# Kernel tuning notes

Hardware: AMD Instinct MI355X
Metric: run time of the kernel (lower is better)

## Reference

```python
"""Two-layer hybrid bidirectional encoder trunk with parallel head groups.

Each layer:
  proj = x @ W_in  (one combined input projection, columns partitioned among 4 head groups)
  group A: multi-head latent attention (low-rank q / kv latents, decoupled shared rotary key), dense bidirectional,
           swept over 128-query blocks
  group B: short gated convolution  B * dwconv3(C * h)
  group C: Conformer convolution module  GLU -> dwconv31 -> LayerNorm(channels) -> swish
  group D: windowed grouped-query attention (|i-j| <= 128) with per-head sink logit, banded 128-blocks, rotary
  mix = concat(A, B, C, D) @ W_out          (W_out rows double as every group's final pointwise projection)
  x = LayerNorm(alpha * x + mix)            (DeepNorm post-norm)
  x = LayerNorm(alpha * x + ExpertChoiceMoE(x))

Inputs: x (BATCH, SEQ, D_MODEL) float32, positions (BATCH, SEQ) int32, per-layer weights stacked on a leading DEPTH axis.
Output: (BATCH, SEQ, D_MODEL).
"""
import jax, jax.numpy as jnp
from jax import lax
import numpy as np

D_MODEL = 1024
BATCH = 8
SEQ = 4096
DEPTH = 2

MLA_HEADS = 4
MLA_Q_RANK = 256
MLA_KV_RANK = 128
MLA_NOPE = 64
MLA_ROPE = 32
MLA_V = 64
MLA_Q_BLOCK = 128
SC_WIDTH = 256
SC_KERNEL = 3
CF_WIDTH = 256
CF_KERNEL = 31
GQ_HEADS = 4
GQ_KV_HEADS = 2
GQ_HEAD_DIM = 64
WINDOW = 128
BLOCK = 128
ROPE_THETA = 10000.0
N_EXPERTS = 16
EXPERT_FF = 1024
EC_CAPACITY_FACTOR = 2
LN_EPS = 1e-5
RMS_EPS = 1e-6
DEEPNORM_ALPHA = (2 * DEPTH) ** 0.25
DEEPNORM_BETA = (8 * DEPTH) ** -0.25
NEG_INF = -1e30

IN_SPLITS = (MLA_Q_RANK, MLA_KV_RANK, MLA_ROPE,
             SC_WIDTH, SC_WIDTH, SC_WIDTH,
             CF_WIDTH, CF_WIDTH,
             GQ_HEADS * GQ_HEAD_DIM, GQ_KV_HEADS * GQ_HEAD_DIM, GQ_KV_HEADS * GQ_HEAD_DIM)
D_IN = sum(IN_SPLITS)
D_MIX = MLA_HEADS * MLA_V + SC_WIDTH + CF_WIDTH + GQ_HEADS * GQ_HEAD_DIM


def layer_norm(x, g, b):
    xf = x.astype(jnp.float32)
    mu = jnp.mean(xf, axis=-1, keepdims=True)
    var = jnp.mean(jnp.square(xf - mu), axis=-1, keepdims=True)
    y = (xf - mu) * lax.rsqrt(var + LN_EPS) * g.astype(jnp.float32) + b.astype(jnp.float32)
    return y.astype(x.dtype)


def rms_norm(x, g):
    xf = x.astype(jnp.float32)
    y = xf * lax.rsqrt(jnp.mean(jnp.square(xf), axis=-1, keepdims=True) + RMS_EPS) * g.astype(jnp.float32)
    return y.astype(x.dtype)


def rope_cos_sin(positions, dim):
    inv = 1.0 / (ROPE_THETA ** (jnp.arange(0, dim, 2, dtype=jnp.float32) / dim))
    ang = positions.astype(jnp.float32)[..., None] * inv
    return jnp.cos(ang), jnp.sin(ang)


def apply_rope(x, cos, sin):
    xf = x.astype(jnp.float32)
    x1, x2 = jnp.split(xf, 2, axis=-1)
    c = cos[:, :, None, :]
    s = sin[:, :, None, :]
    return jnp.concatenate([x1 * c - x2 * s, x2 * c + x1 * s], axis=-1).astype(x.dtype)


def depthwise_conv(x, w):
    k = w.shape[0]
    c = x.shape[-1]
    return lax.conv_general_dilated(
        x, w[:, None, :].astype(x.dtype), window_strides=(1,),
        padding=[(k // 2, k // 2)], dimension_numbers=('NWC', 'WIO', 'NWC'),
        feature_group_count=c)


def mla_attention(q_lat, kv_lat, k_rope, q_norm_g, w_uq, kv_norm_g, w_ukv, cos, sin):
    b, s, _ = q_lat.shape
    h = MLA_HEADS
    dqk = MLA_NOPE + MLA_ROPE
    q = (rms_norm(q_lat, q_norm_g) @ w_uq).reshape(b, s, h, dqk)
    q = jnp.concatenate([q[..., :MLA_NOPE], apply_rope(q[..., MLA_NOPE:], cos, sin)], axis=-1)
    kv = (rms_norm(kv_lat, kv_norm_g) @ w_ukv).reshape(b, s, h, MLA_NOPE + MLA_V)
    k_nope, v = kv[..., :MLA_NOPE], kv[..., MLA_NOPE:]
    k_pe = apply_rope(k_rope[:, :, None, :], cos, sin)
    k = jnp.concatenate([k_nope, jnp.broadcast_to(k_pe, (b, s, h, MLA_ROPE))], axis=-1)
    scale = dqk ** -0.5
    nb = s // MLA_Q_BLOCK
    q_blocks = q.reshape(b, nb, MLA_Q_BLOCK, h, dqk).transpose(1, 0, 2, 3, 4)

    def attend(qb):
        sc = jnp.einsum('bqhd,bkhd->bhqk', qb, k).astype(jnp.float32) * scale
        p = jax.nn.softmax(sc, axis=-1).astype(v.dtype)
        return jnp.einsum('bhqk,bkhd->bqhd', p, v)

    o = lax.map(attend, q_blocks)
    return o.transpose(1, 0, 2, 3, 4).reshape(b, s, h * MLA_V)


def window_gqa(q, k, v, sink, cos, sin):
    b, s, _ = q.shape
    h, kvh, d = GQ_HEADS, GQ_KV_HEADS, GQ_HEAD_DIM
    g = h // kvh
    nb = s // BLOCK
    q = apply_rope(q.reshape(b, s, h, d), cos, sin).reshape(b, nb, BLOCK, kvh, g, d)
    k = apply_rope(k.reshape(b, s, kvh, d), cos, sin)
    v = v.reshape(b, s, kvh, d)
    pad = ((0, 0), (BLOCK, BLOCK), (0, 0), (0, 0))
    kp = jnp.pad(k, pad).reshape(b, nb + 2, BLOCK, kvh, d)
    vp = jnp.pad(v, pad).reshape(b, nb + 2, BLOCK, kvh, d)
    kb = jnp.concatenate([kp[:, :-2], kp[:, 1:-1], kp[:, 2:]], axis=2)
    vb = jnp.concatenate([vp[:, :-2], vp[:, 1:-1], vp[:, 2:]], axis=2)
    sc = jnp.einsum('bnqkgd,bnjkd->bnkgqj', q, kb).astype(jnp.float32) * (d ** -0.5)
    blk = jnp.arange(nb)[:, None]
    q_pos = blk * BLOCK + jnp.arange(BLOCK)[None, :]
    k_pos = (blk - 1) * BLOCK + jnp.arange(3 * BLOCK)[None, :]
    valid = ((jnp.abs(q_pos[:, :, None] - k_pos[:, None, :]) <= WINDOW)
             & (k_pos[:, None, :] >= 0) & (k_pos[:, None, :] < s))
    sc = jnp.where(valid[None, :, None, None], sc, NEG_INF)
    sink_l = jnp.broadcast_to(sink.astype(jnp.float32).reshape(kvh, g, 1, 1), sc.shape[:-1] + (1,))
    p = jax.nn.softmax(jnp.concatenate([sc, sink_l], axis=-1), axis=-1)[..., :-1].astype(v.dtype)
    o = jnp.einsum('bnkgqj,bnjkd->bnqkgd', p, vb)
    return o.reshape(b, s, h * d)


def conformer_conv(a, gate, w_dw, b_dw, g_n, b_n):
    u = a * jax.nn.sigmoid(gate)
    u = depthwise_conv(u, w_dw) + b_dw.astype(u.dtype)
    return jax.nn.silu(layer_norm(u, g_n, b_n))


def expert_choice_moe(x, w_router, b_router, w_gate, w_up, w_down):
    b, s, d = x.shape
    cap = EC_CAPACITY_FACTOR * s // N_EXPERTS
    logits = (x @ w_router).astype(jnp.float32) + b_router.astype(jnp.float32)
    aff = jax.nn.softmax(logits, axis=-1)
    gates, idx = lax.top_k(aff.transpose(0, 2, 1), cap)
    xs = jax.vmap(lambda xb, ib: xb[ib])(x, idx)
    hid = jax.nn.silu(jnp.einsum('becd,edf->becf', xs, w_gate)) * jnp.einsum('becd,edf->becf', xs, w_up)
    o = jnp.einsum('becf,efd->becd', hid, w_down) * gates[..., None].astype(x.dtype)
    y = jax.vmap(lambda ib, ob: jnp.zeros((s, d), ob.dtype).at[ib.reshape(-1)].add(ob.reshape(-1, d)))(idx, o)
    return y


def _normal(k, shape, scale):
    return jax.random.normal(k, shape, jnp.float32) * scale


def setup_inputs(seed: int = 0) -> dict:
    key = jax.random.key(seed)
    ks = jax.random.split(key, 24)
    L = DEPTH
    x = jax.random.normal(ks[0], (BATCH, SEQ, D_MODEL), jnp.float32)
    offset = jax.random.randint(ks[1], (BATCH, 1), 0, 1024, dtype=jnp.int32)
    positions = (offset + jnp.arange(SEQ, dtype=jnp.int32)[None, :]).astype(jnp.int32)
    return {
        "x": x,
        "positions": positions,
        "w_in": _normal(ks[2], (L, D_MODEL, D_IN), D_MODEL ** -0.5),
        "q_norm_g": 1.0 + _normal(ks[3], (L, MLA_Q_RANK), 0.02),
        "w_uq": _normal(ks[4], (L, MLA_Q_RANK, MLA_HEADS * (MLA_NOPE + MLA_ROPE)), MLA_Q_RANK ** -0.5),
        "kv_norm_g": 1.0 + _normal(ks[5], (L, MLA_KV_RANK), 0.02),
        "w_ukv": _normal(ks[6], (L, MLA_KV_RANK, MLA_HEADS * (MLA_NOPE + MLA_V)), MLA_KV_RANK ** -0.5),
        "sconv_w": _normal(ks[7], (L, SC_KERNEL, SC_WIDTH), SC_KERNEL ** -0.5),
        "cconv_w": _normal(ks[8], (L, CF_KERNEL, CF_WIDTH), CF_KERNEL ** -0.5),
        "cconv_b": _normal(ks[9], (L, CF_WIDTH), 0.02),
        "cnorm_g": 1.0 + _normal(ks[10], (L, CF_WIDTH), 0.02),
        "cnorm_b": _normal(ks[11], (L, CF_WIDTH), 0.02),
        "sink": _normal(ks[12], (L, GQ_HEADS), 0.5),
        "w_out": _normal(ks[13], (L, D_MIX, D_MODEL), DEEPNORM_BETA * D_MIX ** -0.5),
        "ln1_g": 1.0 + _normal(ks[14], (L, D_MODEL), 0.02),
        "ln1_b": _normal(ks[15], (L, D_MODEL), 0.02),
        "w_router": _normal(ks[16], (L, D_MODEL, N_EXPERTS), D_MODEL ** -0.5),
        "b_router": _normal(ks[17], (L, N_EXPERTS), 0.01),
        "w_gate": _normal(ks[18], (L, N_EXPERTS, D_MODEL, EXPERT_FF), D_MODEL ** -0.5),
        "w_up": _normal(ks[19], (L, N_EXPERTS, D_MODEL, EXPERT_FF), D_MODEL ** -0.5),
        "w_down": _normal(ks[20], (L, N_EXPERTS, EXPERT_FF, D_MODEL), DEEPNORM_BETA * EXPERT_FF ** -0.5),
        "ln2_g": 1.0 + _normal(ks[21], (L, D_MODEL), 0.02),
        "ln2_b": _normal(ks[22], (L, D_MODEL), 0.02),
    }


def reference(x, positions, w_in, q_norm_g, w_uq, kv_norm_g, w_ukv, sconv_w, cconv_w, cconv_b,
              cnorm_g, cnorm_b, sink, w_out, ln1_g, ln1_b, w_router, b_router, w_gate, w_up,
              w_down, ln2_g, ln2_b):
    cos_a, sin_a = rope_cos_sin(positions, MLA_ROPE)
    cos_d, sin_d = rope_cos_sin(positions, GQ_HEAD_DIM)
    split_points = np.cumsum(IN_SPLITS)[:-1].tolist()
    for l in range(DEPTH):
        proj = x @ w_in[l]
        (q_lat, kv_lat, k_rope, sc_b, sc_c, sc_h, cf_a, cf_g,
         gq_q, gq_k, gq_v) = jnp.split(proj, split_points, axis=-1)
        y_a = mla_attention(q_lat, kv_lat, k_rope, q_norm_g[l], w_uq[l], kv_norm_g[l], w_ukv[l], cos_a, sin_a)
        y_b = sc_b * depthwise_conv(sc_c * sc_h, sconv_w[l])
        y_c = conformer_conv(cf_a, cf_g, cconv_w[l], cconv_b[l], cnorm_g[l], cnorm_b[l])
        y_d = window_gqa(gq_q, gq_k, gq_v, sink[l], cos_d, sin_d)
        mix = jnp.concatenate([y_a, y_b, y_c, y_d], axis=-1) @ w_out[l]
        x = layer_norm(DEEPNORM_ALPHA * x + mix, ln1_g[l], ln1_b[l])
        moe = expert_choice_moe(x, w_router[l], b_router[l], w_gate[l], w_up[l], w_down[l])
        x = layer_norm(DEEPNORM_ALPHA * x + moe, ln2_g[l], ln2_b[l])
    return x
```

## Files before the change

kernel.hip:

```cpp
#include <hip/hip_runtime.h>
#include <hip/hip_cooperative_groups.h>
#include <cstdio>
#include <cstdint>
namespace cg = cooperative_groups;


#define LAS __attribute__((address_space(3)))
typedef unsigned short bf16_t;
typedef short bf16x8 __attribute__((ext_vector_type(8)));
typedef short s16x4 __attribute__((ext_vector_type(4)));
typedef float f32x2 __attribute__((ext_vector_type(2)));
typedef float f32x4 __attribute__((ext_vector_type(4)));
typedef float f32x16 __attribute__((ext_vector_type(16)));
typedef unsigned u32x2 __attribute__((ext_vector_type(2)));
typedef unsigned u32x4 __attribute__((ext_vector_type(4)));
typedef __bf16 bf16x2_t __attribute__((ext_vector_type(2)));
typedef int v4i_t __attribute__((ext_vector_type(4)));
typedef int v8i_t __attribute__((ext_vector_type(8)));

constexpr int NB = 8, SEQ = 4096, DM = 1024, NTOK = NB * SEQ, DEPTH = 2;
constexpr int DIN = 2208, NPROJ = 2304;
constexpr int NE = 16, FF = 1024, CAP = 512, EROWS = NB * CAP;
constexpr float LN_EPS = 1e-5f, RMS_EPS = 1e-6f, ALPHA = 1.41421356237309515f;
constexpr float LOG2E = 1.4426950408889634f;
constexpr int PC_QLAT = 0, PC_KVLAT = 256, PC_KROPE = 384, PC_SCB = 512, PC_SCC = 768, PC_SCH = 1024, PC_CFA = 1280, PC_CFG = 1536, PC_GQQ = 1792, PC_GQK = 2048, PC_GQV = 2176;
constexpr int SC_QLAT = 0, SC_KVLAT = 256, SC_KROPE = 384, SC_SCB = 416, SC_SCC = 672, SC_SCH = 928, SC_CFA = 1184, SC_CFG = 1440, SC_GQQ = 1696, SC_GQK = 1952, SC_GQV = 2080;

constexpr size_t MiB = 1u << 20;
constexpr size_t WS_CTL = 0;
constexpr size_t WS_COSA = 1 * MiB, WS_SINA = 3 * MiB;
constexpr size_t WS_COSD = 5 * MiB, WS_SIND = 9 * MiB;
constexpr size_t WS_SSQQ = 13 * MiB, WS_SSQKV = 13 * MiB + 512 * 1024;
constexpr size_t WS_AFF = 14 * MiB;
constexpr size_t WS_SLOT = 17 * MiB;
constexpr size_t WS_WIN = 20 * MiB;
constexpr size_t WS_WUQ = 25 * MiB;
constexpr size_t WS_WUKV = 25 * MiB + 512 * 1024;
constexpr size_t WS_WOUT = 26 * MiB;
constexpr size_t WS_WGU = 28 * MiB;
constexpr size_t WS_XF8 = 60 * MiB;
constexpr size_t WS_MIXIN = 28 * MiB;
constexpr size_t WS_WD = 92 * MiB;
constexpr size_t WS_XBF = 124 * MiB;
constexpr size_t WS_R1 = 188 * MiB;
constexpr size_t WS_R2 = 332 * MiB;
constexpr size_t WS_QM = WS_R2, WS_KM = WS_R2 + 24 * MiB, WS_VTM = WS_R2 + 48 * MiB, WS_VTG = WS_R2 + 64 * MiB;
constexpr size_t WS_END = 460 * MiB;

constexpr int RING_BYTES = 131072;
constexpr int GIDX_OFF = 131072, GIDX_BYTES = 16384;
constexpr int LDS_BYTES = GIDX_OFF + GIDX_BYTES + 256;

__device__ __forceinline__ unsigned pk2(float lo, float hi) { f32x2 v = {lo, hi}; bf16x2_t b = __builtin_convertvector(v, bf16x2_t); return __builtin_bit_cast(unsigned, b); }
__device__ __forceinline__ bf16_t f2bf(float f) { return (bf16_t)(pk2(f, 0.f) & 0xffffu); }
__device__ __forceinline__ float bf2f(unsigned short h) { return __uint_as_float(((unsigned)h) << 16); }
__device__ __forceinline__ float bflo(unsigned w) { return __uint_as_float(w << 16); }
__device__ __forceinline__ float bfhi(unsigned w) { return __uint_as_float(w & 0xffff0000u); }
__device__ __forceinline__ float wave_sum(float v) {
    v += __int_as_float(__builtin_amdgcn_update_dpp(0, __float_as_int(v), 0xB1, 0xF, 0xF, true));
    v += __int_as_float(__builtin_amdgcn_update_dpp(0, __float_as_int(v), 0x4E, 0xF, 0xF, true));
    v += __int_as_float(__builtin_amdgcn_update_dpp(0, __float_as_int(v), 0x141, 0xF, 0xF, true));
    v += __int_as_float(__builtin_amdgcn_update_dpp(0, __float_as_int(v), 0x140, 0xF, 0xF, true));
    const float r0 = __int_as_float(__builtin_amdgcn_readlane(__float_as_int(v), 0)), r1 = __int_as_float(__builtin_amdgcn_readlane(__float_as_int(v), 16));
    const float r2 = __int_as_float(__builtin_amdgcn_readlane(__float_as_int(v), 32)), r3 = __int_as_float(__builtin_amdgcn_readlane(__float_as_int(v), 48));
    return (r0 + r1) + (r2 + r3);
}

__device__ __forceinline__ void unpack8(const u32x4 w, float* v) { v[0] = bflo(w[0]); v[1] = bfhi(w[0]); v[2] = bflo(w[1]); v[3] = bfhi(w[1]); v[4] = bflo(w[2]); v[5] = bfhi(w[2]); v[6] = bflo(w[3]); v[7] = bfhi(w[3]); }
__device__ __forceinline__ u32x4 pack8(const float* v) { return (u32x4){pk2(v[0], v[1]), pk2(v[2], v[3]), pk2(v[4], v[5]), pk2(v[6], v[7])}; }
__device__ __forceinline__ unsigned cvt4_fp8(const f32x4 v) { int w = __builtin_amdgcn_cvt_pk_fp8_f32(v[0], v[1], 0, false); return (unsigned)__builtin_amdgcn_cvt_pk_fp8_f32(v[2], v[3], w, true); }
__device__ __forceinline__ void acc16_fp8(const u32x4 w, float* v, float sc) {
#pragma unroll
    for (int q = 0; q < 4; ++q) { const f32x2 a = __builtin_amdgcn_cvt_pk_f32_fp8((int)w[q], false), b = __builtin_amdgcn_cvt_pk_f32_fp8((int)w[q], true);
        v[4 * q] += a[0] * sc; v[4 * q + 1] += a[1] * sc; v[4 * q + 2] += b[0] * sc; v[4 * q + 3] += b[1] * sc; }
}
__device__ __forceinline__ void ln_row16(float* v, const float* gg, const float* bb) {
    float s = 0.f;
#pragma unroll
    for (int i = 0; i < 16; ++i) s += v[i];
    const float mean = wave_sum(s) * (1.0f / DM); float s2 = 0.f;
#pragma unroll
    for (int i = 0; i < 16; ++i) { v[i] -= mean; s2 += v[i] * v[i]; }
    const float rstd = 1.0f / sqrtf(wave_sum(s2) * (1.0f / DM) + LN_EPS);
#pragma unroll
    for (int i = 0; i < 16; ++i) v[i] = v[i] * rstd * gg[i] + bb[i];
}
__device__ __forceinline__ float fast_sigmoid(float x) { return __builtin_amdgcn_rcpf(1.f + __expf(-x)); }

namespace pg8 {
constexpr int BM = 256, BK = 64, HALF = 128, HTB = HALF * BK * 2, STAGE_BYTES = 8 * HTB, NXCD = 8, WGM = 8;
__host__ __device__ __forceinline__ int lds_byte(int r, int c) { const int st = (r >> 4) * 2 + (c >> 5), rr = r & 15, cc = c & 31, ob = rr * 64 + cc * 2; return st * 1024 + (ob ^ (((ob >> 9) & 1) << 5)); }
__host__ __device__ __forceinline__ void stage_rc(int b, int& R, int& C) { const int st = b / 1024, sb = b % 1024, swz = sb ^ (((sb >> 9) & 1) << 5); R = (st >> 1) * 16 + swz / 64; C = (st & 1) * 32 + (swz % 64) / 2; }

struct Unit { int pm, pn, e; };
struct Gemm { const bf16_t* A; const bf16_t* Bt; int lda, ldb, K; long strideA, strideB; int sw = 0, sx = 0; };

struct Order {
    int nM, nN, nE, nwg, G, c;
    __device__ __forceinline__ void init(int M, int N, int E, int G_, int c_) { nM = M / BM; nN = N / BM; nE = E; nwg = nM * nN * nE; G = G_; c = c_; }
    __device__ __forceinline__ bool next(int i, Unit& u) const {
        const long L = (long)i * G + c; if (L >= nwg) return false;
        int wgid = (int)L; { const int q = nwg / NXCD, r = nwg % NXCD, xcd = wgid % NXCD, off = wgid / NXCD; wgid = (xcd < r ? xcd * (q + 1) : r * (q + 1) + (xcd - r) * q) + off; }
        const int per = nM * nN; u.e = wgid / per; const int w = wgid % per;
        const int nig = WGM * nN, gid = w / nig, fm = gid * WGM, gsz = (nM - fm) < WGM ? (nM - fm) : WGM;
        u.pm = fm + ((w % nig) % gsz); u.pn = (w % nig) / gsz; return true;
    }
};


struct PanelOrder {
    int e, pm, nN;
    __device__ __forceinline__ void init(int bx, int nN_) { const int xcd = bx & 7, j = bx >> 3; e = xcd * 2 + (j >> 4); pm = j & 15; nN = nN_; }
    __device__ __forceinline__ bool next(int i, Unit& u) const { if (i >= nN) return false; u.e = e; u.pm = pm; u.pn = i; return true; }
};

template <class Epi, bool GATHER, class Sched, int GSTRIDE = BM, bool FP8 = false>
__device__ __forceinline__ void gemm_phase(const int tid, LAS unsigned char* lds, const LAS int* gidx, const Gemm g, const Sched& S, const Epi& E) {
    const int wid = __builtin_amdgcn_readfirstlane(tid >> 6), lane = tid & 63, wr = wid >> 2, wc = wid & 3, fr = lane & 15, fq = lane >> 4;
    int nt = g.K / BK; asm volatile("" : "+s"(nt));
    int Rs[2], Cs[2]; unsigned voffB[2], voffA[2][2];
#pragma unroll
    for (int i = 0; i < 2; ++i) { int R, C; stage_rc(tid * 16 + i * 8192, R, C); Rs[i] = R; Cs[i] = C; voffB[i] = (unsigned)(R * g.ldb + C) * 2u; }
    const size_t kstep = (size_t)(BK * 2);
    const size_t hstepB = (size_t)HALF * g.ldb * 2;
    const unsigned ldsw = (unsigned)wid * 1024u;
    const int aoff = lds_byte(wr * 64 + fr, FP8 ? fq * 16 : fq * 8), boff = lds_byte(wc * 32 + fr, FP8 ? fq * 16 : fq * 8);
    constexpr int KFS = FP8 ? 16 : 1024;
#define PG8_SA(b, h) (((b) * 2 + (h)) * HTB)
#define PG8_SB(b, h) ((4 + (b) * 2 + (h)) * HTB)
#define PG8_STAGE(bufoff, gptr, v0, v1) do { \
        __builtin_amdgcn_global_load_lds((const unsigned*)((gptr) + (v0)), (LAS unsigned*)(lds + (bufoff) + ldsw), 16, 0, 0); \
        __builtin_amdgcn_global_load_lds((const unsigned*)((gptr) + (v1)), (LAS unsigned*)(lds + (bufoff) + ldsw + 8192), 16, 0, 0); } while (0)
#define PG8_STA(bufoff, gptr, V, h) PG8_STAGE(bufoff, gptr, V[h][0], V[h][1])
#define PG8_STB(bufoff, gptr, h) PG8_STAGE(bufoff, (gptr) + (h) * hstepB, voffB[0], voffB[1])
#define PG8_LDA(dst, b, h) do { _Pragma("unroll") for (int m = 0; m < 4; ++m) { if constexpr (FP8) dst##8[m] = *(const LAS v8i_t*)(lds + PG8_SA(b, h) + aoff + m * 2048); \
        else { _Pragma("unroll") for (int k = 0; k < 2; ++k) dst[m][k] = *(const LAS bf16x8*)(lds + PG8_SA(b, h) + aoff + m * 2048 + k * KFS); } } } while (0)
#define PG8_LDB(dst, b, h) do { _Pragma("unroll") for (int n = 0; n < 2; ++n) { if constexpr (FP8) dst##8[n] = *(const LAS v8i_t*)(lds + PG8_SB(b, h) + boff + n * 2048); \
        else { _Pragma("unroll") for (int k = 0; k < 2; ++k) dst[n][k] = *(const LAS bf16x8*)(lds + PG8_SB(b, h) + boff + n * 2048 + k * KFS); } } } while (0)
#define PG8_MMA(ai, bj, At, Bt) do { __builtin_amdgcn_s_setprio(1); _Pragma("unroll") for (int m = 0; m < 4; ++m) _Pragma("unroll") for (int n = 0; n < 2; ++n) { \
        if constexpr (FP8) { acc[ai][bj][m][n] = __builtin_amdgcn_mfma_scale_f32_16x16x128_f8f6f4(Bt##8[n], At##8[m], acc[ai][bj][m][n], 0, 0, 0, g.sw, 0, g.sx); } \
        else { _Pragma("unroll") for (int k = 0; k < 2; ++k) acc[ai][bj][m][n] = __builtin_amdgcn_mfma_f32_16x16x32_bf16(Bt[n][k], At[m][k], acc[ai][bj][m][n], 0, 0, 0); } } \
        __builtin_amdgcn_s_setprio(0); } while (0)
#define PG8_WAIT_V(n) asm volatile("s_waitcnt vmcnt(" #n ")" ::: "memory")
#define PG8_WAIT_L(n) asm volatile("s_waitcnt lgkmcnt(" #n ")" ::: "memory")
#define PG8_BAR __builtin_amdgcn_s_barrier()
#define PG8_SCHED __builtin_amdgcn_sched_barrier(0)
#define PG8_BASEA(u) (GATHER ? (const char*)g.A : (const char*)g.A + ((size_t)(u).e * g.strideA + (size_t)(u).pm * BM * g.lda) * 2)
#define PG8_BASEB(u) ((const char*)g.Bt + ((size_t)(u).e * g.strideB + (size_t)(u).pn * BM * g.ldb) * 2)
#define PG8_VOFF(V, uidx) do { _Pragma("unroll") for (int h = 0; h < 2; ++h) _Pragma("unroll") for (int i = 0; i < 2; ++i) { \
        const int rr_ = h * HALF + Rs[i]; const int arow_ = GATHER ? gidx[(uidx) * GSTRIDE + rr_] : rr_; V[h][i] = (unsigned)(arow_ * g.lda + Cs[i]) * 2u; } } while (0)
    Unit cur, nxt; int ui = 0;
    if (!S.next(0, cur)) return;
    f32x4 acc[2][2][4][2];
#pragma unroll
    for (int a = 0; a < 2; ++a)
#pragma unroll
        for (int b = 0; b < 2; ++b)
#pragma unroll
            for (int m = 0; m < 4; ++m)
#pragma unroll
                for (int n = 0; n < 2; ++n) acc[a][b][m][n] = (f32x4){0.f, 0.f, 0.f, 0.f};
    bf16x8 At[4][2], B0[2][2], B1[2][2];
    v8i_t At8[4], B08[2], B18[2];
    const char* cA = PG8_BASEA(cur); const char* cB = PG8_BASEB(cur);
    PG8_VOFF(voffA, 0);
    PG8_STB(PG8_SB(0, 0), cB, 0); PG8_STB(PG8_SB(0, 1), cB, 1); PG8_STA(PG8_SA(0, 0), cA, voffA, 0); PG8_STA(PG8_SA(0, 1), cA, voffA, 1);
    if (wr == 1) PG8_BAR;
    PG8_WAIT_V(2); PG8_BAR;
    PG8_STB(PG8_SB(1, 0), cB + kstep, 0); PG8_STA(PG8_SA(1, 0), cA + kstep, voffA, 0); PG8_STB(PG8_SB(1, 1), cB + kstep, 1);
    PG8_WAIT_V(6); PG8_BAR;
    for (;;) {
        const bool has_next = S.next(ui + 1, nxt);
        const char* nA = has_next ? PG8_BASEA(nxt) : cA; const char* nB = has_next ? PG8_BASEB(nxt) : cB;
#pragma unroll 1
        for (int t = 0; t < nt; t += 2) {
            const bool last = (t == nt - 2);
            const char* a1 = cA + (size_t)(t + 1) * kstep;
            const char* a2 = last ? nA : cA + (size_t)(t + 2) * kstep; const char* b2 = last ? nB : cB + (size_t)(t + 2) * kstep;
            const char* a3 = a2 + kstep; const char* b3 = b2 + kstep;
            PG8_LDB(B0, 0, 0); PG8_LDB(B1, 0, 1); PG8_SCHED; PG8_LDA(At, 0, 0); PG8_STA(PG8_SA(1, 1), a1, voffA, 1);
            PG8_WAIT_V(8); PG8_WAIT_L(0); PG8_BAR; PG8_MMA(0, 0, At, B0); PG8_MMA(0, 1, At, B1); PG8_BAR; PG8_SCHED;
            if constexpr (GATHER) { if (last && has_next) { PG8_VOFF(voffA, ui + 1); } }
            PG8_LDA(At, 0, 1); PG8_STB(PG8_SB(0, 0), b2, 0); PG8_STB(PG8_SB(0, 1), b2, 1); PG8_STA(PG8_SA(0, 0), a2, voffA, 0);
            PG8_WAIT_V(8); PG8_WAIT_L(0); PG8_BAR; PG8_MMA(1, 0, At, B0); PG8_MMA(1, 1, At, B1); PG8_BAR; PG8_SCHED;
            PG8_LDB(B0, 1, 0); PG8_LDB(B1, 1, 1); PG8_SCHED; PG8_LDA(At, 1, 0); PG8_STA(PG8_SA(0, 1), a2, voffA, 1);
            PG8_WAIT_V(8); PG8_WAIT_L(0); PG8_BAR; PG8_MMA(0, 0, At, B0); PG8_MMA(0, 1, At, B1); PG8_BAR; PG8_SCHED;
            PG8_LDA(At, 1, 1); PG8_STB(PG8_SB(1, 0), b3, 0); PG8_STB(PG8_SB(1, 1), b3, 1); PG8_STA(PG8_SA(1, 0), a3, voffA, 0);
            PG8_WAIT_V(8); PG8_WAIT_L(0); PG8_BAR; PG8_MMA(1, 0, At, B0); PG8_MMA(1, 1, At, B1); PG8_BAR; PG8_SCHED;
        }
        if (wr == 0) PG8_BAR;
        E(acc, cur, wr, wc, fr, fq);
        if (!has_next) break;
#pragma unroll
        for (int a = 0; a < 2; ++a)
#pragma unroll
            for (int b = 0; b < 2; ++b)
#pragma unroll
                for (int m = 0; m < 4; ++m)
#pragma unroll
                    for (int n = 0; n < 2; ++n) acc[a][b][m][n] = (f32x4){0.f, 0.f, 0.f, 0.f};
        cur = nxt; cA = nA; cB = nB; ++ui;
        if (wr == 1) PG8_BAR;
    }
    PG8_WAIT_V(0);
    PG8_BAR;
#undef PG8_SA
#undef PG8_SB
#undef PG8_STAGE
#undef PG8_STA
#undef PG8_STB
#undef PG8_LDA
#undef PG8_LDB
#undef PG8_MMA
#undef PG8_WAIT_V
#undef PG8_WAIT_L
#undef PG8_BAR
#undef PG8_SCHED
#undef PG8_BASEA
#undef PG8_BASEB
#undef PG8_VOFF
}
}

#define EPI_ROWS_BEGIN _Pragma("unroll") for (int ai = 0; ai < 2; ++ai) _Pragma("unroll") for (int m = 0; m < 4; ++m) { const int rt = ai * 128 + wr * 64 + m * 16 + fr; const int row = u.pm * 256 + rt; (void)rt;
#define EPI_ROWS_END asm volatile("" ::: "memory"); }

__host__ __device__ __forceinline__ int perm32(int p) { return ((p >> 2) & 3) * 8 + ((p >> 4) & 1) * 4 + (p & 3); }
__device__ __forceinline__ float dpp_qx1(float v) { return __int_as_float(__builtin_amdgcn_update_dpp(0, __float_as_int(v), 0xB1, 0xF, 0xF, true)); }
__device__ __forceinline__ float dpp_qx2(float v) { return __int_as_float(__builtin_amdgcn_update_dpp(0, __float_as_int(v), 0x4E, 0xF, 0xF, true)); }
__device__ __forceinline__ f32x4 quad_transpose(f32x4 a, int p) {
    const bool o1 = p & 1, o2 = p & 2;
    { const float r0 = dpp_qx1(o1 ? a[0] : a[1]), r1 = dpp_qx1(o1 ? a[2] : a[3]); if (o1) { a[0] = r0; a[2] = r1; } else { a[1] = r0; a[3] = r1; } }
    { const float q0 = dpp_qx2(o2 ? a[0] : a[2]), q1 = dpp_qx2(o2 ? a[1] : a[3]); if (o2) { a[0] = q0; a[1] = q1; } else { a[2] = q0; a[3] = q1; } }
    return a;
}
__device__ __forceinline__ int vperm64(int s) { const int k = s & 63; return (s & ~63) | (32 * ((k >> 2) & 1) + 16 * (k >> 5) + 4 * ((k >> 3) & 3) + (k & 3)); }
__device__ __forceinline__ int vperm16(int s) { const int k = s & 15; return (s & ~15) | ((k & 3) | ((k & 4) << 1) | ((k & 8) >> 1)); }

struct EpiProj {
    bf16_t* proj; float* ssq_q; float* ssq_kv; unsigned char* Km; bf16_t* Vtg;
    const float* cosA; const float* sinA; const float* cosD; const float* sinD;
    __device__ __forceinline__ void operator()(const f32x4 (&acc)[2][2][4][2], const pg8::Unit& u, int wr, int wc, int fr0, int fq0) const {
        int fr = fr0, fq = fq0; asm volatile("" : "+v"(fr), "+v"(fq));
        const int pn = u.pn;
        const bool rp = pn >= 7 || (pn == 1 && wc == 0);
        const float* ct = (pn == 1) ? cosA : cosD; const float* st = (pn == 1) ? sinA : sinD; const int rw = (pn == 1) ? 16 : 32, ro = (pn == 1) ? fq * 4 : (wc & 1) * 16 + fq * 4;
#pragma unroll
        for (int ai = 0; ai < 2; ++ai) {
        f32x4 rc[4], rs[4];
        if (rp) {
#pragma unroll
            for (int m = 0; m < 4; ++m) { const size_t rr = (size_t)(u.pm * 256 + ai * 128 + wr * 64 + m * 16 + fr) * rw + ro; rc[m] = *(const f32x4*)(ct + rr); rs[m] = *(const f32x4*)(st + rr); }
        }
#pragma unroll
        for (int m = 0; m < 4; ++m) { const int rt = ai * 128 + wr * 64 + m * 16 + fr; const int row = u.pm * 256 + rt; (void)rt;
            bf16_t* prow = proj + (size_t)row * NPROJ + pn * 256 + wc * 32 + fq * 4;
            bf16_t* prow8 = proj + (size_t)row * NPROJ + pn * 256 + wc * 32 + fq * 8;
            if (pn >= 3 && pn <= 6) {
                const f32x4 a0 = acc[ai][0][m][0], a1 = acc[ai][0][m][1], g0 = acc[ai][1][m][0], g1 = acc[ai][1][m][1];
                f32x4 o0, o1;
                if (pn <= 4) { o0 = a0 * g0; o1 = a1 * g1; }
                else {
#pragma unroll
                    for (int j = 0; j < 4; ++j) { o0[j] = a0[j] * fast_sigmoid(g0[j]); o1[j] = a1[j] * fast_sigmoid(g1[j]); } }
                *(u32x4*)(proj + (size_t)row * NPROJ + (pn <= 4 ? PC_SCC : PC_CFA) + ((pn - 3) & 1) * 128 + wc * 32 + fq * 8) = (u32x4){pk2(o0[0], o0[1]), pk2(o0[2], o0[3]), pk2(o1[0], o1[1]), pk2(o1[2], o1[3])};
            } else if (pn == 0 || pn == 2) {
                float s = 0.f;
#pragma unroll
                for (int bj = 0; bj < 2; ++bj) { const f32x4 v0 = acc[ai][bj][m][0], v1 = acc[ai][bj][m][1];
                    s += (v0[0] * v0[0] + v0[1] * v0[1] + v0[2] * v0[2] + v0[3] * v0[3]) + (v1[0] * v1[0] + v1[1] * v1[1] + v1[2] * v1[2] + v1[3] * v1[3]);
                    *(u32x4*)(prow8 + bj * 128) = (u32x4){pk2(v0[0], v0[1]), pk2(v0[2], v0[3]), pk2(v1[0], v1[1]), pk2(v1[2], v1[3])}; }
                if (pn == 0) { s += __shfl_xor(s, 16); s += __shfl_xor(s, 32); if (fq == 0) ssq_q[(size_t)row * 4 + wc] = s; }
            } else if (pn == 1) {
                float s = 0.f;
                { const f32x4 v0 = acc[ai][0][m][0], v1 = acc[ai][0][m][1];
                  s += (v0[0] * v0[0] + v0[1] * v0[1] + v0[2] * v0[2] + v0[3] * v0[3]) + (v1[0] * v1[0] + v1[1] * v1[1] + v1[2] * v1[2] + v1[3] * v1[3]);
                  *(u32x4*)(prow8) = (u32x4){pk2(v0[0], v0[1]), pk2(v0[2], v0[3]), pk2(v1[0], v1[1]), pk2(v1[2], v1[3])}; }
                s += __shfl_xor(s, 16); s += __shfl_xor(s, 32); if (fq == 0) ssq_kv[(size_t)row * 4 + wc] = s;
                if (wc == 0) {
                    const f32x4 x1 = acc[ai][1][m][0], x2 = acc[ai][1][m][1];
                    const f32x4 c = rc[m], sn = rs[m];
                    const f32x4 o1 = x1 * c - x2 * sn, o2 = x2 * c + x1 * sn;
                    const u32x2 w12 = {cvt4_fp8(o1), cvt4_fp8(o2)};
                    const int b = row / SEQ, s_ = row % SEQ;
#pragma unroll
                    for (int h = 0; h < 4; ++h) *(u32x2*)(Km + ((size_t)(b * 4 + h) * SEQ + s_) * 96 + 64 + fq * 8) = w12;
                }
            } else if (pn == 7) {
                const int w = wc & 1;
                const f32x4 c = rc[m], sn = rs[m]; (void)w;
                const float sc = 0.125f * LOG2E;
#pragma unroll
                for (int bj = 0; bj < 2; ++bj) { const f32x4 x1 = acc[ai][bj][m][0], x2 = acc[ai][bj][m][1];
                    const f32x4 o1 = (x1 * c - x2 * sn) * sc, o2 = (x2 * c + x1 * sn) * sc;
                    *(u32x4*)(prow8 + bj * 128) = (u32x4){pk2(o1[0], o1[1]), pk2(o1[2], o1[3]), pk2(o2[0], o2[1]), pk2(o2[2], o2[3])}; }
            } else {
                const int w = wc & 1;
                const f32x4 c = rc[m], sn = rs[m]; (void)w;
                { const f32x4 x1 = acc[ai][0][m][0], x2 = acc[ai][0][m][1];
                  const f32x4 o1 = x1 * c - x2 * sn, o2 = x2 * c + x1 * sn;
                  *(u32x4*)(prow8) = (u32x4){pk2(o1[0], o1[1]), pk2(o1[2], o1[3]), pk2(o2[0], o2[1]), pk2(o2[2], o2[3])}; }
                const int b = row / SEQ, s_ = row % SEQ, p = fr & 3, sg = vperm16(s_ - p);
#pragma unroll
                for (int n = 0; n < 2; ++n) { const f32x4 v = quad_transpose(acc[ai][1][m][n], p); const int cv = wc * 32 + n * 16 + fq * 4 + p; const int kvh = cv >> 6, d = cv & 63;
                    *(u32x2*)(Vtg + ((size_t)(b * 2 + kvh) * 64 + d) * SEQ + sg) = (u32x2){pk2(v[0], v[1]), pk2(v[2], v[3])}; }
            }
        asm volatile("" ::: "memory"); }
        }
    }
};

struct EpiQup {
    unsigned char* Qm; const float* ssq_q; const float* cosA; const float* sinA;
    __device__ __forceinline__ void operator()(const f32x4 (&acc)[2][2][4][2], const pg8::Unit& u, int wr, int wc, int fr0, int fq0) const {
        int fr = fr0, fq = fq0; asm volatile("" : "+v"(fr), "+v"(fq));
        f32x4 sqv[2][4];
#pragma unroll
        for (int ai = 0; ai < 2; ++ai)
#pragma unroll
            for (int m = 0; m < 4; ++m) sqv[ai][m] = *(const f32x4*)(ssq_q + (size_t)(u.pm * 256 + ai * 128 + wr * 64 + m * 16 + fr) * 4);
        EPI_ROWS_BEGIN
            const f32x4 sq = sqv[ai][m];
            const float rstd = 1.0f / sqrtf((sq[0] + sq[1] + sq[2] + sq[3]) * (1.0f / 256.0f) + RMS_EPS);
            const int b = row / SEQ, s_ = row % SEQ;
#pragma unroll
            for (int bj = 0; bj < 2; ++bj) {
                const int g0 = u.pn * 256 + bj * 128 + wc * 32;
                if (g0 < 384) {
                    const int h = g0 / 96, j0 = g0 % 96;
                    unsigned char* qp = Qm + ((size_t)(b * 4 + h) * SEQ + s_) * 96 + j0 + fq * 8;
                    f32x4 x1 = acc[ai][bj][m][0] * (rstd * 8.0f), x2 = acc[ai][bj][m][1] * (rstd * 8.0f);
                    if (j0 == 64) {
                        const f32x4 c = *(const f32x4*)(cosA + (size_t)row * 16 + fq * 4), sn = *(const f32x4*)(sinA + (size_t)row * 16 + fq * 4);
                        const f32x4 o1 = x1 * c - x2 * sn, o2 = x2 * c + x1 * sn; x1 = o1; x2 = o2;
                    }
                    *(u32x2*)qp = (u32x2){cvt4_fp8(x1), cvt4_fp8(x2)};
                }
            }
        EPI_ROWS_END
    }
};

struct EpiKVup {
    unsigned char* Km; unsigned char* Vtm; const float* ssq_kv;
    __device__ __forceinline__ void operator()(const f32x4 (&acc)[2][2][4][2], const pg8::Unit& u, int wr, int wc, int fr0, int fq0) const {
        int fr = fr0, fq = fq0; asm volatile("" : "+v"(fr), "+v"(fq));
        f32x4 sqv[2][4];
#pragma unroll
        for (int ai = 0; ai < 2; ++ai)
#pragma unroll
            for (int m = 0; m < 4; ++m) sqv[ai][m] = *(const f32x4*)(ssq_kv + (size_t)(u.pm * 256 + ai * 128 + wr * 64 + m * 16 + fr) * 4);
        EPI_ROWS_BEGIN
            const f32x4 sq = sqv[ai][m];
            const float rstd = 1.0f / sqrtf((sq[0] + sq[1] + sq[2] + sq[3]) * (1.0f / 128.0f) + RMS_EPS);
            const int b = row / SEQ, s_ = row % SEQ;
#pragma unroll
            for (int bj = 0; bj < 2; ++bj) {
                const int h = u.pn * 2 + bj;
                if (wc < 2) {
                    unsigned char* kp = Km + ((size_t)(b * 4 + h) * SEQ + s_) * 96 + wc * 32 + fq * 8;
                    *(u32x2*)kp = (u32x2){cvt4_fp8(acc[ai][bj][m][0] * rstd), cvt4_fp8(acc[ai][bj][m][1] * rstd)};
                } else {
                    const int p = fr & 3, sg = vperm64(s_ - p);
#pragma unroll
                    for (int n = 0; n < 2; ++n) { const f32x4 v = quad_transpose(acc[ai][bj][m][n] * rstd, p); const int d = (wc - 2) * 32 + n * 16 + fq * 4 + p;
                        *(unsigned*)(Vtm + ((size_t)(b * 4 + h) * 64 + d) * SEQ + sg) = cvt4_fp8(v); }
                }
            }
        EPI_ROWS_END
    }
};

struct EpiOut {
    bf16_t* xb;
    __device__ __forceinline__ void operator()(const f32x4 (&acc)[2][2][4][2], const pg8::Unit& u, int wr, int wc, int fr0, int fq0) const {
        int fr = fr0, fq = fq0; asm volatile("" : "+v"(fr), "+v"(fq));
        u32x4 xr[2][4][2];
#pragma unroll
        for (int ai = 0; ai < 2; ++ai)
#pragma unroll
            for (int m = 0; m < 4; ++m)
#pragma unroll
                for (int bj = 0; bj < 2; ++bj) xr[ai][m][bj] = *(const u32x4*)(xb + (size_t)(u.pm * 256 + ai * 128 + wr * 64 + m * 16 + fr) * DM + u.pn * 256 + wc * 32 + fq * 8 + bj * 128);
        EPI_ROWS_BEGIN
            bf16_t* xp = xb + (size_t)row * DM + u.pn * 256 + wc * 32 + fq * 8;
#pragma unroll
            for (int bj = 0; bj < 2; ++bj) { const u32x4 x4 = xr[ai][m][bj]; const f32x4 a0 = acc[ai][bj][m][0], a1 = acc[ai][bj][m][1];
                *(u32x4*)(xp + bj * 128) = (u32x4){pk2(bflo(x4[0]) * ALPHA + a0[0], bfhi(x4[0]) * ALPHA + a0[1]), pk2(bflo(x4[1]) * ALPHA + a0[2], bfhi(x4[1]) * ALPHA + a0[3]),
                                                   pk2(bflo(x4[2]) * ALPHA + a1[0], bfhi(x4[2]) * ALPHA + a1[1]), pk2(bflo(x4[3]) * ALPHA + a1[2], bfhi(x4[3]) * ALPHA + a1[3])}; }
        EPI_ROWS_END
    }
};

struct EpiGateUp {
    unsigned char* hid8;
    __device__ __forceinline__ void operator()(const f32x4 (&acc)[2][2][4][2], const pg8::Unit& u, int wr, int wc, int fr0, int fq0) const {
        int fr = fr0, fq = fq0; asm volatile("" : "+v"(fr), "+v"(fq));
        EPI_ROWS_BEGIN
            unsigned char* hp = hid8 + ((size_t)u.e * EROWS + row) * FF + u.pn * 128 + wc * 32 + fq * 8;
            f32x4 o4[2];
#pragma unroll
            for (int n = 0; n < 2; ++n) { const f32x4 g = acc[ai][0][m][n], up = acc[ai][1][m][n];
                f32x4 e, r;
#pragma unroll
                for (int j = 0; j < 4; ++j) e[j] = __builtin_amdgcn_exp2f(-g[j]);
                const f32x4 d = e + 1.0f;
#pragma unroll
                for (int j = 0; j < 4; ++j) r[j] = __builtin_amdgcn_rcpf(d[j]);
                o4[n] = (g * up) * r; }
            int w0 = __builtin_amdgcn_cvt_pk_fp8_f32(o4[0][0], o4[0][1], 0, false); w0 = __builtin_amdgcn_cvt_pk_fp8_f32(o4[0][2], o4[0][3], w0, true);
            int w1 = __builtin_amdgcn_cvt_pk_fp8_f32(o4[1][0], o4[1][1], 0, false); w1 = __builtin_amdgcn_cvt_pk_fp8_f32(o4[1][2], o4[1][3], w1, true);
            *(u32x2*)hp = (u32x2){(unsigned)w0, (unsigned)w1};
        EPI_ROWS_END
    }
};

struct EpiDown {
    unsigned char* slab8; const LAS float* gate_l;
    __device__ __forceinline__ void operator()(const f32x4 (&acc)[2][2][4][2], const pg8::Unit& u, int wr, int wc, int fr0, int fq0) const {
        int fr = fr0, fq = fq0; asm volatile("" : "+v"(fr), "+v"(fq));
        EPI_ROWS_BEGIN
            const float gt = gate_l[rt] * 64.0f;
            unsigned char* sp = slab8 + ((size_t)u.e * EROWS + row) * DM + (u.pn * 16 + wc * 4 + fq) * 16;
            unsigned w[4];
#pragma unroll
            for (int bj = 0; bj < 2; ++bj) { const f32x4 v0 = acc[ai][bj][m][0] * gt, v1 = acc[ai][bj][m][1] * gt;
                int a = __builtin_amdgcn_cvt_pk_fp8_f32(v0[0], v0[1], 0, false); a = __builtin_amdgcn_cvt_pk_fp8_f32(v0[2], v0[3], a, true);
                int b = __builtin_amdgcn_cvt_pk_fp8_f32(v1[0], v1[1], 0, false); b = __builtin_amdgcn_cvt_pk_fp8_f32(v1[2], v1[3], b, true);
                w[2 * bj] = (unsigned)a; w[2 * bj + 1] = (unsigned)b; }
            *(u32x4*)sp = (u32x4){w[0], w[1], w[2], w[3]};
        EPI_ROWS_END
    }
};

__device__ __forceinline__ int crow(int r, int hi) { return (r & 3) + 8 * (r >> 2) + 4 * hi; }

__device__ __forceinline__ float max3f(float a, float b, float c) { float r; asm("v_max3_f32 %0, %1, %2, %3" : "=v"(r) : "v"(a), "v"(b), "v"(c)); return r; }
#define SBAR() __builtin_amdgcn_sched_barrier(0)

template <int DK, bool WIN>
__device__ __forceinline__ void attn_unit(const int tid, LAS unsigned char* lds, const bf16_t* Qw, int qstride, const bf16_t* Kb, int kstride, const bf16_t* Vt,
                                          bf16_t* Ow, int ostride, int qpos0, int t_lo, int t_hi, float sink_l2) {
    constexpr int KROW = DK * 2, KT = 64 * KROW, VT = 8192, NS = DK / 16, NQK = 2 * NS, CPR = DK / 8, NKP = KT / 1024, NP = (NKP > 8 ? 2 : 1) + 1, VBASE = 3 * KT;
    constexpr float THR = 8.0f;
    const int lane = tid & 63, r32 = lane & 31, hi = lane >> 5, wid = __builtin_amdgcn_readfirstlane(tid >> 6);
    bf16x8 qr[NS];
#pragma unroll
    for (int s = 0; s < NS; ++s) qr[s] = *(const bf16x8*)(Qw + (size_t)r32 * qstride + s * 16 + hi * 8);
    const int kp0 = wid, kp1 = (wid + 8 < NKP) ? wid + 8 : wid;
    int koff0, koff1, voff;
    { const int L0 = kp0 * 64 + lane, r0 = L0 / CPR, c0 = L0 % CPR, f0 = (DK == 96) ? ((r0 >> 2) & 3) : ((r0 >> 1) & 7); koff0 = r0 * kstride + ((c0 ^ f0) * 8);
      const int L1 = kp1 * 64 + lane, r1 = L1 / CPR, c1 = L1 % CPR, f1 = (DK == 96) ? ((r1 >> 2) & 3) : ((r1 >> 1) & 7); koff1 = r1 * kstride + ((c1 ^ f1) * 8);
      const int Lv = wid * 64 + lane, dv = Lv >> 3, cv = Lv & 7; voff = dv * SEQ + ((cv ^ ((dv >> 1) & 7)) * 8); }
#define AT_DMA(tk, tv, sk, sv) do { const int tk_ = (tk) < t_hi ? (tk) : t_hi - 1, tv_ = (tv) < t_hi ? (tv) : t_hi - 1; \
        __builtin_amdgcn_global_load_lds((const unsigned*)(Kb + (size_t)tk_ * 64 * kstride + koff0), (LAS unsigned*)(lds + (sk) * KT + kp0 * 1024), 16, 0, 0); \
        if (NP == 3) __builtin_amdgcn_global_load_lds((const unsigned*)(Kb + (size_t)tk_ * 64 * kstride + koff1), (LAS unsigned*)(lds + (sk) * KT + kp1 * 1024), 16, 0, 0); \
        __builtin_amdgcn_global_load_lds((const unsigned*)(Vt + (size_t)tv_ * 64 + voff), (LAS unsigned*)(lds + VBASE + (sv) * VT + wid * 1024), 16, 0, 0); } while (0)
#define AT_WAITBAR(n) do { asm volatile("s_waitcnt vmcnt(%0)" :: "n"(n) : "memory"); __builtin_amdgcn_s_barrier(); asm volatile("" ::: "memory"); } while (0)
    int kaddr[NS], vaddr[4];
    { const int fk = (DK == 96) ? ((r32 >> 2) & 3) : ((r32 >> 1) & 7), fv = (r32 >> 1) & 7;
#pragma unroll
      for (int s = 0; s < NS; ++s) kaddr[s] = r32 * KROW + (((2 * s + hi) ^ fk) * 16);
#pragma unroll
      for (int q = 0; q < 4; ++q) vaddr[q] = VBASE + r32 * 128 + (((2 * q + hi) ^ fv) * 16); }
#define AT_LDK(ko, i) (*(const LAS bf16x8*)(lds + (ko) + (DK == 96 ? kaddr[((i) >> 1) & 1] + 64 * ((i) >> 2) : kaddr[(i) >> 1]) + ((i) & 1) * 32 * KROW))
#define AT_LDV(dst, vo, j) do { dst = *(const LAS bf16x8*)(lds + (vo) + vaddr[(j) >> 1] + ((j) & 1) * 32 * 128); } while (0)
#define AT_MASK(X0, X1, t) do { if (WIN) { const int qpos_ = qpos0 + r32, kbase_ = (t) * 64 + 4 * hi; \
        _Pragma("unroll") for (int r = 0; r < 16; ++r) { const int kp_ = kbase_ + (r & 3) + 8 * (r >> 2); int d0_ = qpos_ - kp_; d0_ = d0_ < 0 ? -d0_ : d0_; int d1_ = qpos_ - kp_ - 32; d1_ = d1_ < 0 ? -d1_ : d1_; \
            if (d0_ > 128) X0[r] = -INFINITY; if (d1_ > 128) X1[r] = -INFINITY; } } } while (0)
#define AT_HQ(X0, X1, h) do { if ((h) < 8) { X0[2 * ((h) & 7)] = __builtin_amdgcn_exp2f(X0[2 * ((h) & 7)]); X0[2 * ((h) & 7) + 1] = __builtin_amdgcn_exp2f(X0[2 * ((h) & 7) + 1]); pw[0][(h) & 7] = pk2(X0[2 * ((h) & 7)], X0[2 * ((h) & 7) + 1]); } \
        else { X1[2 * ((h) & 7)] = __builtin_amdgcn_exp2f(X1[2 * ((h) & 7)]); X1[2 * ((h) & 7) + 1] = __builtin_amdgcn_exp2f(X1[2 * ((h) & 7) + 1]); pw[1][(h) & 7] = pk2(X1[2 * ((h) & 7)], X1[2 * ((h) & 7) + 1]); } } while (0)
#define AT_PB(j) __builtin_bit_cast(bf16x8, (u32x4){pw[(j) >> 2][4 * (((j) >> 1) & 1)], pw[(j) >> 2][4 * (((j) >> 1) & 1) + 1], pw[(j) >> 2][4 * (((j) >> 1) & 1) + 2], pw[(j) >> 2][4 * (((j) >> 1) & 1) + 3]})
    float m_ref = 0.f, l_run = 0.f;
    f32x16 ot[2]; ot[0] = f32x16{}; ot[1] = f32x16{};
    f32x16 pA0, pA1, pB0, pB1;
    f32x16 negm;
    unsigned pw[2][8];
#define AT_REGION_A(X0, X1, N0, N1, ko, vo) do { bf16x8 kf[NQK]; kf[0] = AT_LDK(ko, 0); kf[1] = AT_LDK(ko, 1); kf[2] = AT_LDK(ko, 2); kf[3] = AT_LDK(ko, 3); \
        SBAR(); \
        _Pragma("unroll") for (int i = 0; i < NQK; ++i) { \
            if (i + 4 < NQK) kf[i + 4] = AT_LDK(ko, i + 4); else AT_LDV(vf[i + 4 - NQK], vo, i + 4 - NQK); \
            if ((i & 1) == 0) N0 = __builtin_amdgcn_mfma_f32_32x32x16_bf16(kf[i], qr[i >> 1], i < 2 ? negm : N0, 0, 0, 0); \
            else N1 = __builtin_amdgcn_mfma_f32_32x32x16_bf16(kf[i], qr[i >> 1], i < 2 ? negm : N1, 0, 0, 0); \
            if (i < 16 - NQK) { AT_HQ(X0, X1, 2 * i); AT_HQ(X0, X1, 2 * i + 1); } else { AT_HQ(X0, X1, i + 16 - NQK); } \
            SBAR(); } } while (0)
#define AT_REGION_B(X0, X1, N0, N1, vo, DOMAX) do { \
        float sa_ = 0.f, sb_ = 0.f, sc_ = 0.f, sd_ = 0.f; \
        _Pragma("unroll") for (int j = 0; j < 8; ++j) { \
            if (j + 4 < 8) AT_LDV(vf[j + 4], vo, j + 4); \
            ot[j & 1] = __builtin_amdgcn_mfma_f32_32x32x16_bf16(vf[j], AT_PB(j), ot[j & 1], 0, 0, 0); \
            if (j < 4) { sa_ += X0[4 * j]; sb_ += X0[4 * j + 1]; sc_ += X0[4 * j + 2]; sd_ += X0[4 * j + 3]; } else { sa_ += X1[4 * (j - 4)]; sb_ += X1[4 * (j - 4) + 1]; sc_ += X1[4 * (j - 4) + 2]; sd_ += X1[4 * (j - 4) + 3]; } \
            if (DOMAX && !WIN) { if (j == 2) { mxa = max3f(N0[0], N0[1], N1[0]); mxb = max3f(N0[2], N0[3], N1[1]); mxa = max3f(mxa, N1[2], N1[3]); } \
                if (j == 3) { mxa = max3f(mxa, N0[4], N0[5]); mxb = max3f(mxb, N0[6], N0[7]); mxa = max3f(mxa, N1[4], N1[5]); } \
                if (j == 4) { mxb = max3f(mxb, N1[6], N1[7]); mxa = max3f(mxa, N0[8], N0[9]); mxb = max3f(mxb, N0[10], N0[11]); } \
                if (j == 5) { mxa = max3f(mxa, N1[8], N1[9]); mxb = max3f(mxb, N1[10], N1[11]); mxa = max3f(mxa, N0[12], N0[13]); } \
                if (j == 6) { mxb = max3f(mxb, N0[14], N0[15]); mxa = max3f(mxa, N1[12], N1[13]); } \
                if (j == 7) { mxb = max3f(mxb, N1[14], N1[15]); } } \
            SBAR(); } \
        l_run += (sa_ + sb_) + (sc_ + sd_); } while (0)
#define AT_ROWMAX_ALL(X0, X1) do { mxa = max3f(X0[0], X0[1], X1[0]); mxb = max3f(X0[2], X0[3], X1[1]); mxa = max3f(mxa, X1[2], X1[3]); \
        _Pragma("unroll") for (int r = 4; r < 16; r += 4) { mxa = max3f(mxa, X0[r], X0[r + 1]); mxb = max3f(mxb, X0[r + 2], X0[r + 3]); mxa = max3f(mxa, X1[r], X1[r + 1]); mxb = max3f(mxb, X1[r + 2], X1[r + 3]); } } while (0)
#define AT_RM_FINISH(rm) do { rm = fmaxf(mxa, mxb); auto rr_ = __builtin_amdgcn_permlane32_swap(__float_as_uint(rm), __float_as_uint(rm), false, false); rm = fmaxf(__uint_as_float(rr_[0]), __uint_as_float(rr_[1])); } while (0)
#define AT_ROT() do { const int t_ = s0; s0 = s1; s1 = s2; s2 = t_; } while (0)
#define AT_BODY(X0, X1, N0, N1, T) do { float mxa = 0.f, mxb = 0.f, rm_; bf16x8 vf[8]; \
        AT_DMA((T) + 3, (T) + 2, s0, s2); \
        AT_REGION_A(X0, X1, N0, N1, s1 * KT, s0 * VT); \
        AT_REGION_B(X0, X1, N0, N1, s0 * VT, true); \
        if (WIN) { AT_MASK(N0, N1, (T) + 1); AT_ROWMAX_ALL(N0, N1); } \
        AT_RM_FINISH(rm_); \
        if (__any(rm_ > THR)) { const float dl_ = fmaxf(rm_, 0.f); m_ref += dl_; const float f_ = __builtin_amdgcn_exp2f(-dl_); l_run *= f_; \
            _Pragma("unroll") for (int r = 0; r < 16; ++r) { N0[r] -= dl_; N1[r] -= dl_; ot[0][r] *= f_; ot[1][r] *= f_; negm[r] = -m_ref; } } \
        AT_WAITBAR(NP); AT_ROT(); } while (0)
    int s0 = 0, s1 = 1, s2 = 2;
    AT_DMA(t_lo, t_lo, 0, 0); AT_DMA(t_lo + 1, t_lo + 1, 1, 1); AT_DMA(t_lo + 2, t_lo + 2, 2, 2);
    AT_WAITBAR(2 * NP);
    {
#pragma unroll
        for (int i = 0; i < NQK; ++i) { const bf16x8 kf = AT_LDK(0, i);
            if ((i & 1) == 0) pA0 = __builtin_amdgcn_mfma_f32_32x32x16_bf16(kf, qr[i >> 1], i < 2 ? f32x16{} : pA0, 0, 0, 0);
            else pA1 = __builtin_amdgcn_mfma_f32_32x32x16_bf16(kf, qr[i >> 1], i < 2 ? f32x16{} : pA1, 0, 0, 0); }
        asm volatile("s_nop 7\n\ts_nop 7" : "+v"(pA0), "+v"(pA1));
        AT_MASK(pA0, pA1, t_lo);
        float mxa, mxb, rm; AT_ROWMAX_ALL(pA0, pA1); AT_RM_FINISH(rm);
        const float ref = (rm == -INFINITY) ? 0.f : rm; m_ref = ref;
#pragma unroll
        for (int r = 0; r < 16; ++r) { pA0[r] -= ref; pA1[r] -= ref; negm[r] = -ref; }
    }
    AT_WAITBAR(NP);
    int t = t_lo;
    for (; t + 2 < t_hi; t += 2) { AT_BODY(pA0, pA1, pB0, pB1, t); AT_BODY(pB0, pB1, pA0, pA1, t + 1); }
    AT_BODY(pA0, pA1, pB0, pB1, t);
    {
        float mxa = 0.f, mxb = 0.f; (void)mxa; (void)mxb; bf16x8 vf[8];
        AT_LDV(vf[0], s0 * VT, 0); AT_LDV(vf[1], s0 * VT, 1); AT_LDV(vf[2], s0 * VT, 2); AT_LDV(vf[3], s0 * VT, 3);
#pragma unroll
        for (int h = 0; h < 16; ++h) AT_HQ(pB0, pB1, h);
        AT_REGION_B(pB0, pB1, pA0, pA1, s0 * VT, false);
        AT_WAITBAR(0);
    }
#undef AT_DMA
#undef AT_WAITBAR
#undef AT_LDK
#undef AT_LDV
#undef AT_MASK
#undef AT_HQ
#undef AT_PB
#undef AT_REGION_A
#undef AT_REGION_B
#undef AT_ROWMAX_ALL
#undef AT_RM_FINISH
#undef AT_ROT
#undef AT_BODY
    { auto rr = __builtin_amdgcn_permlane32_swap(__float_as_uint(l_run), __float_as_uint(l_run), false, false); l_run = __uint_as_float(rr[0]) + __uint_as_float(rr[1]); }
    if (WIN) l_run += __builtin_amdgcn_exp2f(sink_l2 - m_ref);
    const float inv = 1.0f / l_run;
    int lane2 = lane; asm volatile("" : "+v"(lane2));
    bf16_t* op = Ow + (size_t)(lane2 & 31) * ostride + 4 * (lane2 >> 5);
#pragma unroll
    for (int db = 0; db < 2; ++db)
#pragma unroll
        for (int g = 0; g < 4; ++g)
            *(u32x2*)(op + db * 32 + 8 * g) = (u32x2){pk2(ot[db][4 * g] * inv, ot[db][4 * g + 1] * inv), pk2(ot[db][4 * g + 2] * inv, ot[db][4 * g + 3] * inv)};
}

__device__ __forceinline__ v8i_t mk8(const u32x4 a, const u32x4 b) { return (v8i_t){(int)a[0], (int)a[1], (int)a[2], (int)a[3], (int)b[0], (int)b[1], (int)b[2], (int)b[3]}; }
#define F8_MMA(A, B, C, SB) __builtin_amdgcn_mfma_scale_f32_32x32x64_f8f6f4(A, B, C, 0, 0, 0, 0x7F7F7F7F, 0, SB)

__device__ __forceinline__ void attn_mla_f8(const int tid, LAS unsigned char* lds, const unsigned char* Qw, const unsigned char* Kb, const unsigned char* Vt, bf16_t* Ow, int ostride) {
    constexpr int KT = 6144, VT = 4096, VBASE = 3 * KT, NT = SEQ / 64, NP = 2;
    constexpr float THR = 8.0f, BIAS = 5.0f;
    constexpr int SQ = 0x7C7C7C7C;
    const int lane = tid & 63, r32 = lane & 31, hi = lane >> 5, wid = __builtin_amdgcn_readfirstlane(tid >> 6);
    v8i_t q0, q1;
    { const unsigned char* qp = Qw + (size_t)r32 * 96;
      q0 = mk8(*(const u32x4*)(qp + 32 * hi), *(const u32x4*)(qp + 32 * hi + 16));
      const u32x4 c = *(const u32x4*)(qp + 64), d = *(const u32x4*)(qp + 80); q1 = mk8(c, d); if (hi) q1 = (v8i_t){0, 0, 0, 0, 0, 0, 0, 0}; }
    const bool aK = wid < 6, bV = wid < 2;
    const unsigned char* pa; const unsigned char* pb;
    { const int L = wid * 64 + lane, row = L / 6, c = L % 6; const int ok = row * 96 + ((c ^ ((row >> 3) & 1)) * 16);
      const int Lv = (aK ? 0 : wid - 6) * 64 + lane, dv = Lv >> 2, cv = Lv & 3; const int ov = dv * SEQ + ((cv ^ ((dv >> 2) & 3)) * 16);
      const int Lw = (wid + 2) * 64 + lane, dw = (Lw >> 2) & 63, cw = Lw & 3; const int ow = dw * SEQ + ((cw ^ ((dw >> 2) & 3)) * 16);
      pa = aK ? Kb + ok : Vt + ov; pb = bV ? Vt + ow : pa; }
    const int dstA0 = aK ? wid * 1024 : VBASE + (wid - 6) * 1024, dstB0 = bV ? VBASE + (wid + 2) * 1024 : dstA0;
    const int stepA = aK ? KT : VT, stepB = bV ? VT : stepA;
    const int incA = aK ? KT : 64, incB = bV ? 64 : incA;
#define F8_DMA(tk, tv, sk, sv) do { \
        __builtin_amdgcn_global_load_lds((const unsigned*)pa, (LAS unsigned*)(lds + dstA0 + (aK ? (sk) : (sv)) * stepA), 16, 0, 0); \
        __builtin_amdgcn_global_load_lds((const unsigned*)pb, (LAS unsigned*)(lds + dstB0 + (bV ? (sv) : (aK ? (sk) : (sv))) * stepB), 16, 0, 0); \
        pa += incA; pb += incB; } while (0)
#define F8_WAITBAR(n) do { asm volatile("s_waitcnt vmcnt(%0) lgkmcnt(0)" :: "n"(n) : "memory"); __builtin_amdgcn_s_barrier(); asm volatile("" ::: "memory"); } while (0)
    const int fk = (r32 >> 3) & 1, fv = (r32 >> 2) & 3;
    const int ka0 = r32 * 96 + (((2 * hi) ^ fk) * 16), ka1 = r32 * 96 + ((4 ^ fk) * 16), va0 = VBASE + r32 * 64 + (((2 * hi) ^ fv) * 16);
#define F8_LDK(ko, kb, c) mk8(*(const LAS u32x4*)(lds + (ko) + ((c) ? ka1 : ka0) + (kb) * 3072), *(const LAS u32x4*)(lds + (ko) + (((c) ? ka1 : ka0) ^ 16) + (kb) * 3072))
#define F8_LDV(vo, db) mk8(*(const LAS u32x4*)(lds + (vo) + va0 + (db) * 2048), *(const LAS u32x4*)(lds + (vo) + (va0 ^ 16) + (db) * 2048))
#define F8_HQ(X0, X1, h) do { if ((h) < 8) { X0[2 * (h)] = __builtin_amdgcn_exp2f(X0[2 * (h)]); X0[2 * (h) + 1] = __builtin_amdgcn_exp2f(X0[2 * (h) + 1]); \
            pw[(h) >> 1] = __builtin_amdgcn_cvt_pk_fp8_f32(X0[2 * (h)], X0[2 * (h) + 1], pw[(h) >> 1], ((h) & 1) != 0); } \
        else { X1[2 * ((h) - 8)] = __builtin_amdgcn_exp2f(X1[2 * ((h) - 8)]); X1[2 * ((h) - 8) + 1] = __builtin_amdgcn_exp2f(X1[2 * ((h) - 8) + 1]); \
            pw[4 + (((h) - 8) >> 1)] = __builtin_amdgcn_cvt_pk_fp8_f32(X1[2 * ((h) - 8)], X1[2 * ((h) - 8) + 1], pw[4 + (((h) - 8) >> 1)], ((h) & 1) != 0); } } while (0)
    float m_ref = 0.f;
    f32x16 ot0 = f32x16{}, ot1 = f32x16{}, lacc = f32x16{};
    f32x16 pA0, pA1, pB0, pB1, negm;
    int pw[8] = {0, 0, 0, 0, 0, 0, 0, 0};
    const v8i_t ones8 = {0x38383838, 0x38383838, 0x38383838, 0x38383838, 0x38383838, 0x38383838, 0x38383838, 0x38383838};
#define F8_PIN(V) asm volatile("" : "+v"(V))
#define F8_REGION_A(X0, X1, N0, N1, vo) do { \
        SBAR(); \
        N0 = F8_MMA(kf00, q0, negm, SQ); F8_PIN(N0); F8_HQ(X0, X1, 0); F8_HQ(X0, X1, 1); F8_HQ(X0, X1, 2); F8_HQ(X0, X1, 3); SBAR(); \
        N1 = F8_MMA(kf10, q0, negm, SQ); F8_PIN(N1); vf0 = F8_LDV(vo, 0); F8_HQ(X0, X1, 4); F8_HQ(X0, X1, 5); F8_HQ(X0, X1, 6); F8_HQ(X0, X1, 7); SBAR(); \
        N0 = F8_MMA(kf01, q1, N0, SQ); F8_PIN(N0); vf1 = F8_LDV(vo, 1); F8_HQ(X0, X1, 8); F8_HQ(X0, X1, 9); F8_HQ(X0, X1, 10); F8_HQ(X0, X1, 11); SBAR(); \
        N1 = F8_MMA(kf11, q1, N1, SQ); F8_PIN(N1); F8_HQ(X0, X1, 12); F8_HQ(X0, X1, 13); F8_HQ(X0, X1, 14); F8_HQ(X0, X1, 15); SBAR(); } while (0)
#define F8_REGION_B(X0, X1, N0, N1, DOMAX, kn) do { const v8i_t pb_ = (v8i_t){pw[0], pw[1], pw[2], pw[3], pw[4], pw[5], pw[6], pw[7]}; \
        ot0 = F8_MMA(vf0, pb_, ot0, 0x7F7F7F7F); F8_PIN(ot0); \
        kf00 = F8_LDK(kn, 0, 0); kf10 = F8_LDK(kn, 1, 0); \
        if (DOMAX) { mxa = fmaxf(fmaxf(N0[0], N0[1]), N1[0]); mxb = fmaxf(fmaxf(N0[2], N0[3]), N1[1]); mxa = fmaxf(fmaxf(mxa, N1[2]), N1[3]); \
            _Pragma("unroll") for (int r = 4; r < 8; r += 4) { mxa = fmaxf(fmaxf(mxa, N0[r]), N0[r + 1]); mxb = fmaxf(fmaxf(mxb, N0[r + 2]), N0[r + 3]); mxa = fmaxf(fmaxf(mxa, N1[r]), N1[r + 1]); mxb = fmaxf(fmaxf(mxb, N1[r + 2]), N1[r + 3]); } \
            asm volatile("" : "+v"(mxa), "+v"(mxb)); } \
        SBAR(); \
        ot1 = F8_MMA(vf1, pb_, ot1, 0x7F7F7F7F); F8_PIN(ot1); \
        kf01 = F8_LDK(kn, 0, 1); kf11 = F8_LDK(kn, 1, 1); \
        if (DOMAX) { \
            _Pragma("unroll") for (int r = 8; r < 16; r += 4) { mxa = fmaxf(fmaxf(mxa, N0[r]), N0[r + 1]); mxb = fmaxf(fmaxf(mxb, N0[r + 2]), N0[r + 3]); mxa = fmaxf(fmaxf(mxa, N1[r]), N1[r + 1]); mxb = fmaxf(fmaxf(mxb, N1[r + 2]), N1[r + 3]); } \
            asm volatile("" : "+v"(mxa), "+v"(mxb)); } \
        SBAR(); \
        lacc = F8_MMA(ones8, pb_, lacc, 0x7F7F7F7F); F8_PIN(lacc); } while (0)
#define F8_RM_FINISH(rm) do { rm = fmaxf(mxa, mxb); auto rr_ = __builtin_amdgcn_permlane32_swap(__float_as_uint(rm), __float_as_uint(rm), false, false); rm = fmaxf(__uint_as_float(rr_[0]), __uint_as_float(rr_[1])); } while (0)
#define F8_ROT() do { const int t_ = s0; s0 = s1; s1 = s2; s2 = t_; } while (0)
#define F8_BODY(X0, X1, N0, N1, T) do { float mxa = 0.f, mxb = 0.f, rm_; v8i_t vf0, vf1; \
        F8_DMA(0, 0, s1, s2); \
        F8_REGION_A(X0, X1, N0, N1, s0 * VT); \
        F8_REGION_B(X0, X1, N0, N1, true, s2 * KT); \
        F8_RM_FINISH(rm_); \
        if (__any(rm_ > THR)) { const float dl_ = fmaxf(rm_ - BIAS, 0.f); m_ref += dl_; const float f_ = __builtin_amdgcn_exp2f(-dl_); \
            _Pragma("unroll") for (int r = 0; r < 16; ++r) { N0[r] -= dl_; N1[r] -= dl_; ot0[r] *= f_; ot1[r] *= f_; lacc[r] *= f_; negm[r] = -m_ref; } } \
        F8_WAITBAR(NP); F8_ROT(); } while (0)
    int s0 = 0, s1 = 1, s2 = 2;
    v8i_t kf00, kf10, kf01, kf11;
    F8_DMA(0, 0, 0, 0); F8_DMA(1, 1, 1, 1); F8_DMA(2, 2, 2, 2);
    pa -= (aK ? 0 : 64); pb -= (bV ? 64 : (aK ? 0 : 64));
    F8_WAITBAR(2 * NP);
    {
        const v8i_t k00 = F8_LDK(0, 0, 0), k10 = F8_LDK(0, 1, 0), k01 = F8_LDK(0, 0, 1), k11 = F8_LDK(0, 1, 1);
        pA0 = F8_MMA(k00, q0, f32x16{}, SQ); pA1 = F8_MMA(k10, q0, f32x16{}, SQ); pA0 = F8_MMA(k01, q1, pA0, SQ); pA1 = F8_MMA(k11, q1, pA1, SQ);
        float mxa, mxb, rm;
        mxa = fmaxf(fmaxf(pA0[0], pA0[1]), pA1[0]); mxb = fmaxf(fmaxf(pA0[2], pA0[3]), pA1[1]); mxa = fmaxf(fmaxf(mxa, pA1[2]), pA1[3]);
#pragma unroll
        for (int r = 4; r < 16; r += 4) { mxa = fmaxf(fmaxf(mxa, pA0[r]), pA0[r + 1]); mxb = fmaxf(fmaxf(mxb, pA0[r + 2]), pA0[r + 3]); mxa = fmaxf(fmaxf(mxa, pA1[r]), pA1[r + 1]); mxb = fmaxf(fmaxf(mxb, pA1[r + 2]), pA1[r + 3]); }
        F8_RM_FINISH(rm);
        const float ref = rm - BIAS; m_ref = ref;
#pragma unroll
        for (int r = 0; r < 16; ++r) { pA0[r] -= ref; pA1[r] -= ref; negm[r] = -ref; }
    }
    F8_WAITBAR(NP);
    F8_DMA(0, 0, 0, 2);
    pa -= (aK ? 0 : 64); pb -= (bV ? 64 : (aK ? 0 : 64));
    kf00 = F8_LDK(KT, 0, 0); kf10 = F8_LDK(KT, 1, 0); kf01 = F8_LDK(KT, 0, 1); kf11 = F8_LDK(KT, 1, 1);
    F8_WAITBAR(NP);
    int t = 0;
    for (; t + 2 < NT; t += 2) { F8_BODY(pA0, pA1, pB0, pB1, t); F8_BODY(pB0, pB1, pA0, pA1, t + 1); }
    F8_BODY(pA0, pA1, pB0, pB1, t);
    {
        float mxa = 0.f, mxb = 0.f; (void)mxa; (void)mxb;
        const v8i_t vf0 = F8_LDV(s0 * VT, 0), vf1 = F8_LDV(s0 * VT, 1);
        F8_HQ(pB0, pB1, 0); F8_HQ(pB0, pB1, 1); F8_HQ(pB0, pB1, 2); F8_HQ(pB0, pB1, 3); F8_HQ(pB0, pB1, 4); F8_HQ(pB0, pB1, 5); F8_HQ(pB0, pB1, 6); F8_HQ(pB0, pB1, 7); F8_HQ(pB0, pB1, 8); F8_HQ(pB0, pB1, 9); F8_HQ(pB0, pB1, 10); F8_HQ(pB0, pB1, 11); F8_HQ(pB0, pB1, 12); F8_HQ(pB0, pB1, 13); F8_HQ(pB0, pB1, 14); F8_HQ(pB0, pB1, 15);
        F8_REGION_B(pB0, pB1, pA0, pA1, false, s2 * KT);
        F8_WAITBAR(0);
    }
#undef F8_DMA
#undef F8_WAITBAR
#undef F8_LDK
#undef F8_LDV
#undef F8_HQ
#undef F8_REGION_A
#undef F8_PIN
#undef F8_REGION_B
#undef F8_RM_FINISH
#undef F8_ROT
#undef F8_BODY
    const float inv = 1.0f / lacc[0];
    int lane2 = lane; asm volatile("" : "+v"(lane2));
    bf16_t* op = Ow + (size_t)(lane2 & 31) * ostride + 4 * (lane2 >> 5);
#pragma unroll
    for (int g = 0; g < 4; ++g) {
        *(u32x2*)(op + 8 * g) = (u32x2){pk2(ot0[4 * g] * inv, ot0[4 * g + 1] * inv), pk2(ot0[4 * g + 2] * inv, ot0[4 * g + 3] * inv)};
        *(u32x2*)(op + 32 + 8 * g) = (u32x2){pk2(ot1[4 * g] * inv, ot1[4 * g + 1] * inv), pk2(ot1[4 * g + 2] * inv, ot1[4 * g + 3] * inv)}; }
}

__device__ __forceinline__ void conv_unit(const int tid, LAS unsigned char* lds, const bf16_t* proj, bf16_t* mixin, int tile,
                                          const float* sconv_w, const float* cconv_w, const float* cconv_b, const float* cnorm_g, const float* cnorm_b) {
    const int lane = tid & 63, wave = tid >> 6;
    const int t0 = tile * 64;
    const int s0 = t0 % SEQ;
    LAS bf16_t* ul = (LAS bf16_t*)lds;
    LAS float* vl = (LAS float*)(lds + 94 * 256 * 2);
    {
        u32x4 av[6];
#pragma unroll
        for (int q = 0; q < 6; ++q) { const int it = tid + q * 512; const int r = it >> 5, ch = (it & 31) * 8; const int sp = s0 - 15 + r;
            av[q] = (u32x4){0, 0, 0, 0};
            if (it < 94 * 32 && sp >= 0 && sp < SEQ) av[q] = *(const u32x4*)(proj + (size_t)(t0 - 15 + r) * NPROJ + PC_CFA + ch); }
#pragma unroll
        for (int q = 0; q < 6; ++q) { const int it = tid + q * 512; const int r = it >> 5, ch = (it & 31) * 8;
            if (it < 94 * 32) *(LAS u32x4*)(ul + r * 256 + ch) = av[q]; }
    }
#pragma unroll
    for (int qq = 0; qq < 2; ++qq) {
        u32x4 bbv[2], cv[2][3];
#pragma unroll
        for (int q = 0; q < 2; ++q) { const int it = tid + (qq * 2 + q) * 512; const int r = it >> 5, ch = (it & 31) * 8; const int sp = s0 + r;
            const bf16_t* pr = proj + (size_t)(t0 + r) * NPROJ;
            bbv[q] = *(const u32x4*)(pr + PC_SCB + ch);
#pragma unroll
            for (int k = 0; k < 3; ++k) { const int sq = sp + k - 1; cv[q][k] = (u32x4){0, 0, 0, 0};
                if (sq >= 0 && sq < SEQ) cv[q][k] = *(const u32x4*)(pr + (ptrdiff_t)(k - 1) * NPROJ + PC_SCC + ch); } }
#pragma unroll
        for (int q = 0; q < 2; ++q) { const int it = tid + (qq * 2 + q) * 512; const int r = it >> 5, ch = (it & 31) * 8;
            float acc8[8];
#pragma unroll
            for (int i = 0; i < 8; ++i) acc8[i] = 0.f;
#pragma unroll
            for (int k = 0; k < 3; ++k) { float cc[8]; unpack8(cv[q][k], cc);
                const f32x4 w0 = *(const f32x4*)(sconv_w + k * 256 + ch), w1 = *(const f32x4*)(sconv_w + k * 256 + ch + 4);
#pragma unroll
                for (int i = 0; i < 4; ++i) { acc8[i] += w0[i] * cc[i]; acc8[4 + i] += w1[i] * cc[4 + i]; } }
            float bf[8]; unpack8(bbv[q], bf);
#pragma unroll
            for (int i = 0; i < 8; ++i) acc8[i] *= bf[i];
            *(u32x4*)(mixin + (size_t)(t0 + r) * DM + 256 + ch) = pack8(acc8); }
    }
    __syncthreads();
    {
        const int c = tid & 255, half = tid >> 8;
        float w[31];
#pragma unroll
        for (int k = 0; k < 31; ++k) w[k] = cconv_w[k * 256 + c];
        const float bias = cconv_b[c];
        float uu[62];
#pragma unroll
        for (int i = 0; i < 62; ++i) uu[i] = bf2f(ul[(half * 32 + i) * 256 + c]);
#pragma unroll
        for (int tt = 0; tt < 32; ++tt) {
            float a0 = bias, a1 = 0.f;
#pragma unroll
            for (int k = 0; k < 30; k += 2) { a0 += w[k] * uu[tt + k]; a1 += w[k + 1] * uu[tt + k + 1]; }
            a0 += w[30] * uu[tt + 30];
            vl[(half * 32 + tt) * 256 + c] = a0 + a1;
        }
    }
    __syncthreads();
    {
        const f32x4 gg = *(const f32x4*)(cnorm_g + lane * 4), bb = *(const f32x4*)(cnorm_b + lane * 4);
        for (int tt = 0; tt < 8; ++tt) {
            const int t = wave * 8 + tt;
            f32x4 v = *(const LAS f32x4*)(vl + t * 256 + lane * 4);
            const float mean = wave_sum(v[0] + v[1] + v[2] + v[3]) * (1.0f / 256.0f);
            v = v - mean;
            const float var = wave_sum(v[0] * v[0] + v[1] * v[1] + v[2] * v[2] + v[3] * v[3]) * (1.0f / 256.0f);
            const float rstd = 1.0f / sqrtf(var + LN_EPS);
            f32x4 y = v * rstd * gg + bb;
#pragma unroll
            for (int j = 0; j < 4; ++j) y[j] = y[j] * fast_sigmoid(y[j]);
            *(u32x2*)(mixin + (size_t)(t0 + t) * DM + 512 + lane * 4) = (u32x2){pk2(y[0], y[1]), pk2(y[2], y[3])};
        }
    }
    __syncthreads();
}

enum { SRC_IN = 0, SRC_UQ, SRC_UKV, SRC_PLAIN };
__device__ __forceinline__ int src_col_in(int n) {
    const int tile = n >> 8, p = n & 255;
    switch (tile) {
        case 0: return SC_QLAT + p;
        case 1: return p < 128 ? SC_KVLAT + p : (p < 160 ? SC_KROPE + (p - 128) : -1);
        case 2: return SC_SCB + p;
        case 3: return p < 128 ? SC_SCC + p : SC_SCH + (p - 128); case 4: return p < 128 ? SC_SCC + 128 + p : SC_SCH + 128 + (p - 128);
        case 5: return p < 128 ? SC_CFA + p : SC_CFG + (p - 128); case 6: return p < 128 ? SC_CFA + 128 + p : SC_CFG + 128 + (p - 128);
        case 7: { const int hh = p >> 6, pp = p & 63, w = pp >> 5, nn = (pp >> 4) & 1, j = pp & 15; return SC_GQQ + hh * 64 + 16 * w + j + 32 * nn; }
        default: { if (p < 128) { const int hh = p >> 6, pp = p & 63, w = pp >> 5, nn = (pp >> 4) & 1, j = pp & 15; return SC_GQK + hh * 64 + 16 * w + j + 32 * nn; } return SC_GQV + (p - 128); }
    }
}
__device__ __forceinline__ void transpose_item(const float* W0, const float* W1, int kind, int K, int Nsrc, int Nvalid, bf16_t* WT, const float* kscale, float mult,
                                               LAS float* scr, int item, int nblk, int lane) {
    const int kb = item / nblk, nb = item % nblk, k0 = 64 * kb, n0 = 32 * nb;
    const int n = n0 + (lane & 31);
    const float* src = nullptr;
    if (kind == SRC_IN) { const int tl = n >> 8; const bool pm_ = (tl == 0) || (tl >= 2 && tl <= 6) || (tl == 1 && (n & 255) < 128);
        const int sc = src_col_in(pm_ ? ((n & ~31) + perm32(n & 31)) : n); if (sc >= 0) src = W0 + sc; }
    else if (kind == SRC_UQ || kind == SRC_UKV) { if (n < Nvalid) src = W0 + n; }
    else if (kind == SRC_PLAIN) { src = W0 + (n & ~31) + perm32(n & 31); }
    else { const int j = n >> 8, r = n & 255; src = (r < 128) ? W0 + 128 * j + r : W1 + 128 * j + (r - 128); }
#pragma unroll 8
    for (int i = 0; i < 32; ++i) { const int kk = 2 * i + (lane >> 5); float v = 0.f; if (src) v = src[(size_t)(k0 + kk) * Nsrc]; if (kscale) v *= kscale[k0 + kk] * mult; scr[kk * 33 + (lane & 31)] = v; }
    asm volatile("s_waitcnt lgkmcnt(0)" ::: "memory");
    const int c = lane & 7;
#pragma unroll
    for (int j = 0; j < 4; ++j) { const int nn = (lane >> 3) + 8 * j; const LAS float* s = scr + (8 * c) * 33 + nn;
        u32x4 o; o.x = pk2(s[0 * 33], s[1 * 33]); o.y = pk2(s[2 * 33], s[3 * 33]); o.z = pk2(s[4 * 33], s[5 * 33]); o.w = pk2(s[6 * 33], s[7 * 33]);
        *(u32x4*)(WT + (size_t)(n0 + nn) * K + k0 + 8 * c) = o; }
    asm volatile("s_waitcnt lgkmcnt(0)" ::: "memory");
}
constexpr int SRC_GU = 9;

__device__ __forceinline__ void transpose64(const float* Wsrc, int Nsrc, bf16_t* WTdst, int K, LAS float* scr, int lane) {
    f32x4 v[16];
#pragma unroll
    for (int i = 0; i < 16; ++i) v[i] = __builtin_nontemporal_load((const f32x4*)(Wsrc + (size_t)(4 * i + (lane >> 4)) * Nsrc + (lane & 15) * 4));
#pragma unroll
    for (int i = 0; i < 16; ++i) { LAS float* d = scr + (4 * i + (lane >> 4)) * 65 + (lane & 15) * 4; d[0] = v[i][0]; d[1] = v[i][1]; d[2] = v[i][2]; d[3] = v[i][3]; }
    asm volatile("s_waitcnt lgkmcnt(0)" ::: "memory");
    const int c = lane & 7;
#pragma unroll
    for (int j = 0; j < 8; ++j) { const int nn = (lane >> 3) + 8 * j; const LAS float* s = scr + (8 * c) * 65 + (nn & 32) + perm32(nn & 31);
        u32x4 o; o.x = pk2(s[0 * 65], s[1 * 65]); o.y = pk2(s[2 * 65], s[3 * 65]); o.z = pk2(s[4 * 65], s[5 * 65]); o.w = pk2(s[6 * 65], s[7 * 65]);
        *(u32x4*)(WTdst + (size_t)nn * K + 8 * c) = o; }
    asm volatile("s_waitcnt lgkmcnt(0)" ::: "memory");
}


__device__ __forceinline__ void transpose64_fp8(const float* Wsrc, int Nsrc, unsigned char* WTdst, int Kb, float sc, LAS float* scr, int lane) {
    f32x4 v[16];
#pragma unroll
    for (int i = 0; i < 16; ++i) v[i] = __builtin_nontemporal_load((const f32x4*)(Wsrc + (size_t)(4 * i + (lane >> 4)) * Nsrc + (lane & 15) * 4));
#pragma unroll
    for (int i = 0; i < 16; ++i) { LAS float* d = scr + (4 * i + (lane >> 4)) * 65 + (lane & 15) * 4; d[0] = v[i][0]; d[1] = v[i][1]; d[2] = v[i][2]; d[3] = v[i][3]; }
    asm volatile("s_waitcnt lgkmcnt(0)" ::: "memory");
    const int c = lane & 7;
#pragma unroll
    for (int j = 0; j < 8; ++j) { const int nn = (lane >> 3) + 8 * j; const LAS float* s = scr + (8 * c) * 65 + (nn & 32) + perm32(nn & 31);
        int w0 = __builtin_amdgcn_cvt_pk_fp8_f32(s[0 * 65] * sc, s[1 * 65] * sc, 0, false); w0 = __builtin_amdgcn_cvt_pk_fp8_f32(s[2 * 65] * sc, s[3 * 65] * sc, w0, true);
        int w1 = __builtin_amdgcn_cvt_pk_fp8_f32(s[4 * 65] * sc, s[5 * 65] * sc, 0, false); w1 = __builtin_amdgcn_cvt_pk_fp8_f32(s[6 * 65] * sc, s[7 * 65] * sc, w1, true);
        *(u32x2*)(WTdst + (size_t)nn * Kb + 8 * c) = (u32x2){(unsigned)w0, (unsigned)w1}; }
    asm volatile("s_waitcnt lgkmcnt(0)" ::: "memory");
}

#define XB_TMO      128
#define XB_XCNT(j)  (256  + 64 * (j))
#define XB_XSUB(j)  (1280 + 64 * (j))
#define XB_XGEN(j)  (2304 + 64 * (j))
#define XB_TOP      3328
#define XB_TOPGEN   3392
#define XB_SPIN_CAP (1u << 22)
__device__ __forceinline__ unsigned xb_ld(unsigned* p)              { return __hip_atomic_load(p, __ATOMIC_RELAXED, __HIP_MEMORY_SCOPE_AGENT); }
__device__ __forceinline__ unsigned xb_add(unsigned* p, unsigned v) { return __hip_atomic_fetch_add(p, v, __ATOMIC_RELAXED, __HIP_MEMORY_SCOPE_AGENT); }
__device__ __forceinline__ unsigned xb_xcc_id() { return (unsigned)__builtin_amdgcn_s_getreg((3 << 11) | 20) & 0xFu; }
#define XB_SPIN(cond, bar) do { unsigned _sp = 0; while (cond) { __builtin_amdgcn_s_sleep(1); \
    if ((++_sp & 255u) == 0u) { if (xb_ld(&(bar)[XB_TMO])) break; if (_sp > XB_SPIN_CAP) { atomicAdd(&(bar)[XB_TMO], 1u); break; } } } } while (0)
__device__ __forceinline__ void xcd_barrier_complete(unsigned* bar, unsigned x, unsigned& nloc, unsigned& nx) {
    const unsigned G = gridDim.x * gridDim.y * gridDim.z;
    unsigned sum, cnt, mine, sp = 0u;
    for (;;) {
        sum = 0u; cnt = 0u; mine = 0u;
#pragma unroll
        for (unsigned j = 0; j < 16; ++j) { const unsigned c = xb_ld(&bar[XB_XCNT(j)]); sum += c; cnt += (c > 0u) ? 1u : 0u; mine = (j == x) ? c : mine; }
        if (sum == G) break;
        __builtin_amdgcn_s_sleep(1);
        if ((++sp & 255u) == 0u) { if (xb_ld(&bar[XB_TMO])) break; if (sp > XB_SPIN_CAP) { atomicAdd(&bar[XB_TMO], 1u); break; } }
    }
    nloc = mine > 0u ? mine : 1u; nx = cnt > 0u ? cnt : 1u;
}
__device__ __forceinline__ void xcd_barrier(unsigned* bar, volatile LAS unsigned* st) {
    asm volatile("" : "+s"(bar));
    asm volatile("s_waitcnt vmcnt(0)" ::: "memory");
    __syncthreads();
    if (threadIdx.x == 0) {
        __builtin_amdgcn_s_waitcnt(0);
        const unsigned x = xb_xcc_id();
        unsigned nloc = st[0], nx = st[1];
        if (nloc == 0u) { xcd_barrier_complete(bar, x, nloc, nx); st[0] = nloc; st[1] = nx; }
        __builtin_amdgcn_fence(__ATOMIC_RELEASE, "agent"); asm volatile("s_waitcnt vmcnt(0)" ::: "memory");
        const unsigned old = xb_add(&bar[XB_XSUB(x)], 1u);
        const unsigned gen = old / nloc;
        if (old + 1u == (gen + 1u) * nloc) {
            __builtin_amdgcn_fence(__ATOMIC_RELEASE, "agent");
            asm volatile("s_waitcnt vmcnt(0)" ::: "memory");
            (void)xb_add(&bar[XB_TOP], 1u);
            XB_SPIN(xb_ld(&bar[XB_TOP]) < (gen + 1u) * nx, bar);
            __builtin_amdgcn_fence(__ATOMIC_ACQUIRE, "agent");
            xb_add(&bar[XB_XGEN(x)], 1u);
            asm volatile("s_waitcnt vmcnt(0)" ::: "memory");
        } else {
            XB_SPIN(xb_ld(&bar[XB_XGEN(x)]) == gen, bar);
            __builtin_amdgcn_fence(__ATOMIC_ACQUIRE, "agent");
            asm volatile("s_waitcnt vmcnt(0)" ::: "memory");
        }
    }
    __syncthreads();
}

struct Args { const void* in[23]; float* out; unsigned char* ws; int ph_lo, ph_hi; };
constexpr int NPH = 10;

__global__ void __launch_bounds__(512, 2) fwd_kernel(Args args) {
    extern __shared__ __attribute__((aligned(16))) unsigned char lds_raw[];
    typedef const __attribute__((address_space(4))) unsigned char* kaptr_t;
#define PH_PROLOG \
    kaptr_t ka = (kaptr_t)__builtin_amdgcn_kernarg_segment_ptr(); asm volatile("" : "+s"(ka)); \
    unsigned char* ws = ((unsigned char* const __attribute__((address_space(4)))*)ka)[24]; float* xres = ((float* const __attribute__((address_space(4)))*)ka)[23]; (void)xres; (void)ws; \
    int G = gridDim.x, bx = blockIdx.x; asm volatile("" : "+s"(G), "+s"(bx)); const int vcu = (G % 8 == 0) ? (bx % 8) * (G / 8) + bx / 8 : bx; const int NGW = G * 8; (void)NGW; \
    int tid = threadIdx.x; asm volatile("" : "+v"(tid)); const int lane = tid & 63, wave = __builtin_amdgcn_readfirstlane(tid >> 6); const int gw = vcu * 8 + wave; (void)lane; (void)gw;
#define INF(i) ((const float*)(((const void* const __attribute__((address_space(4)))*)ka)[i]))
#define WSP(T, off) ((T*)(ws + (off)))
    volatile LAS unsigned* xb_st = (volatile LAS unsigned*)((LAS unsigned char*)lds_raw + GIDX_OFF + GIDX_BYTES);
    if (threadIdx.x < 2) xb_st[threadIdx.x] = 0u;
    if (threadIdx.x == 0) (void)xb_add((unsigned*)args.ws + 4096 + XB_XCNT(xb_xcc_id()), 1u);
    __syncthreads();
#define GRID_SYNC() xcd_barrier((unsigned*)args.ws + 4096, xb_st)
    const int lo = args.ph_lo, hi = args.ph_hi;
    LAS unsigned char* lds = (LAS unsigned char*)lds_raw;
#ifndef PHMASK
#define PHMASK 0x3ff
#endif
#define IN_PH(k) (((PHMASK >> ((k) % NPH)) & 1) && lo <= (k) && (k) < hi)
#ifndef PROBE_PH
#define PROBE_PH -1
#endif
#ifndef PROBE_N
#define PROBE_N 1
#endif
#define REPS(k) for (int rep_ = 0; rep_ < ((PROBE_PH == (k)) ? 1 + PROBE_N : 1); ++rep_)
#ifndef PROBE_SUB
#define PROBE_SUB -1
#endif
#define SUBREPS(i) for (int r2_ = 0; r2_ < ((PROBE_SUB == (i)) ? 2 : 1); ++r2_)
#define SEAM(k) do { if (IN_PH(k) && IN_PH((k) + 1)) GRID_SYNC(); } while (0)

#define CONVERT_SMALL(lw, scr_off) do { LAS float* scr = (LAS float*)(lds + (scr_off) + wave * 8448); \
            constexpr int I_IN = 16 * 72, I_UQ = 4 * 16, I_UKV = 2 * 16, I_OUT = 16 * 32; \
            for (int it = gw; it < I_IN + I_UQ + I_UKV + I_OUT; it += NGW) { \
                int r = it; \
                if (r < I_IN) { transpose_item(INF(2) + (size_t)(lw) * DM * DIN, nullptr, SRC_IN, DM, DIN, 0, WSP(bf16_t, WS_WIN), nullptr, 1.f, scr, r, 72, lane); continue; } r -= I_IN; \
                if (r < I_UQ) { transpose_item(INF(4) + (size_t)(lw) * 256 * 384, nullptr, SRC_UQ, 256, 384, 384, WSP(bf16_t, WS_WUQ), INF(3) + (lw) * 256, 0.10206207261596575f * LOG2E, scr, r, 16, lane); continue; } r -= I_UQ; \
                if (r < I_UKV) { transpose_item(INF(6) + (size_t)(lw) * 128 * 512, nullptr, SRC_UKV, 128, 512, 512, WSP(bf16_t, WS_WUKV), INF(5) + (lw) * 128, 1.f, scr, r, 16, lane); continue; } r -= I_UKV; \
                transpose_item(INF(13) + (size_t)(lw) * DM * DM, nullptr, SRC_PLAIN, DM, DM, DM, WSP(bf16_t, WS_WOUT), nullptr, 1.f, scr, r, 32, lane); \
            } } while (0)
    {
        if (IN_PH(0)) REPS(0) {
            PH_PROLOG
            CONVERT_SMALL(0, 0);
            {
                const int* positions = (const int*)INF(1);
                float* cosA = WSP(float, WS_COSA); float* sinA = WSP(float, WS_SINA); float* cosD = WSP(float, WS_COSD); float* sinD = WSP(float, WS_SIND);
                LAS float* inv_l = (LAS float*)(lds + 8 * 8448);
                if (tid < 48) inv_l[tid] = (tid < 16) ? 1.0f / powf(10000.0f, (float)(2 * tid) / 32.0f) : 1.0f / powf(10000.0f, (float)(2 * (tid - 16)) / 64.0f);
                __syncthreads();
                for (int i = bx * 512 + tid; i < NTOK * 48; i += G * 512) {
                    const int t = i / 48, j = i % 48; const float a = (float)positions[t] * inv_l[j];
                    float sn, cs; sincosf(a, &sn, &cs);
                    if (j < 16) { cosA[t * 16 + j] = cs; sinA[t * 16 + j] = sn; } else { cosD[t * 32 + j - 16] = cs; sinD[t * 32 + j - 16] = sn; }
                }
                const float* x_in = INF(0); bf16_t* xbf = WSP(bf16_t, WS_XBF);
                for (int m = gw; m < NTOK; m += 4 * NGW) {
                    f32x4 v[4][4];
#pragma unroll
                    for (int r = 0; r < 4; ++r)
#pragma unroll
                        for (int j = 0; j < 4; ++j) v[r][j] = __builtin_nontemporal_load((const f32x4*)(x_in + (size_t)(m + r * NGW) * DM) + lane + 64 * j);
#pragma unroll
                    for (int r = 0; r < 4; ++r)
#pragma unroll
                        for (int j = 0; j < 4; ++j) ((u32x2*)(xbf + (size_t)(m + r * NGW) * DM) + lane)[64 * j] = (u32x2){pk2(v[r][j][0], v[r][j][1]), pk2(v[r][j][2], v[r][j][3])};
                }
            }
        }
        SEAM(0);
    }
    for (int l = 0; l < DEPTH; ++l) {
        const int P = l * NPH;
        if (IN_PH(P + 1)) REPS(1) {
            PH_PROLOG
            pg8::Gemm g{WSP(bf16_t, WS_XBF), WSP(bf16_t, WS_WIN), DM, DM, DM, 0, 0}; pg8::Order S; S.init(NTOK, NPROJ, 1, G, bx);
            EpiProj E{WSP(bf16_t, WS_R1), WSP(float, WS_SSQQ), WSP(float, WS_SSQKV), WSP(unsigned char, WS_KM), WSP(bf16_t, WS_VTG), WSP(float, WS_COSA), WSP(float, WS_SINA), WSP(float, WS_COSD), WSP(float, WS_SIND)};
            pg8::gemm_phase<EpiProj, false, pg8::Order>(tid, lds, nullptr, g, S, E);
            {
                const int nwg = (NTOK / 256) * (NPROJ / 256), nfull = nwg % G;
                if (nfull != 0 && bx >= nfull) {
                    LAS float* scr = (LAS float*)(lds + wave * 16640);
                    const float* w_down = INF(20);
                    const int nidle = G - nfull;
                    for (int it = (bx - nfull) * 8 + wave; it < NE * 256; it += nidle * 8) {
                        const int e = it >> 8, r = it & 255, kb = r >> 4, nb = r & 15;
                        const size_t wo = ((size_t)l * NE + e) * DM * FF;
                        transpose64_fp8(w_down + wo + (size_t)kb * 64 * DM + nb * 64, DM, WSP(unsigned char, WS_WD) + ((size_t)e * DM + nb * 64) * FF + kb * 64, FF, 64.0f, scr, lane);
                    }
                }
            }
        }
        SEAM(P + 1);
        if (IN_PH(P + 2)) REPS(2) {
            { PH_PROLOG
              pg8::Gemm g{WSP(bf16_t, WS_R1) + PC_QLAT, WSP(bf16_t, WS_WUQ), NPROJ, 256, 256, 0, 0}; pg8::Order S; S.init(NTOK, 512, 1, G, bx);
              EpiQup E{WSP(unsigned char, WS_QM), WSP(float, WS_SSQQ), WSP(float, WS_COSA), WSP(float, WS_SINA)}; pg8::gemm_phase<EpiQup, false, pg8::Order>(tid, lds, nullptr, g, S, E); }
            { PH_PROLOG
              pg8::Gemm g{WSP(bf16_t, WS_R1) + PC_KVLAT, WSP(bf16_t, WS_WUKV), NPROJ, 128, 128, 0, 0}; pg8::Order S; S.init(NTOK, 512, 1, G, bx);
              EpiKVup E{WSP(unsigned char, WS_KM), WSP(unsigned char, WS_VTM), WSP(float, WS_SSQKV)}; pg8::gemm_phase<EpiKVup, false, pg8::Order>(tid, lds, nullptr, g, S, E); }
        }
        SEAM(P + 2);
        if (IN_PH(P + 3)) REPS(3) {
            SUBREPS(0) { PH_PROLOG
              const int per = (512 + G - 1) / G;
              bf16_t* mixin = WSP(bf16_t, WS_MIXIN);
              for (int u = vcu * per; u < (vcu + 1) * per && u < 512; ++u) {
                const int bh = u >> 4, qb = u & 15, b = bh >> 2, h = bh & 3;
                const unsigned char* Qw = WSP(unsigned char, WS_QM) + ((size_t)bh * SEQ + qb * 256 + wave * 32) * 96;
                bf16_t* Ow = mixin + ((size_t)b * SEQ + qb * 256 + wave * 32) * DM + h * 64;
                attn_mla_f8(tid, lds, Qw, WSP(unsigned char, WS_KM) + (size_t)bh * SEQ * 96, WSP(unsigned char, WS_VTM) + (size_t)bh * 64 * SEQ, Ow, DM);
              } }
            SUBREPS(1) { PH_PROLOG
              const int per = (512 + G - 1) / G;
              bf16_t* mixin = WSP(bf16_t, WS_MIXIN); const bf16_t* proj = WSP(bf16_t, WS_R1); const float* sink = INF(12);
              for (int u = vcu * per; u < (vcu + 1) * per && u < 512; ++u) {
                const int bk = u >> 5, nb = u & 31, b = bk >> 1, kvh = bk & 1;
                const int gi = wave >> 2, qoff = nb * 128 + (wave & 3) * 32, hq = kvh * 2 + gi;
                const bf16_t* Qw = proj + ((size_t)b * SEQ + qoff) * NPROJ + PC_GQQ + hq * 64;
                const bf16_t* Kb = proj + (size_t)b * SEQ * NPROJ + PC_GQK + kvh * 64;
                bf16_t* Ow = mixin + ((size_t)b * SEQ + qoff) * DM + 768 + hq * 64;
                const int t_lo = (2 * nb - 2) < 0 ? 0 : (2 * nb - 2), t_hi = (2 * nb + 4) > 64 ? 64 : (2 * nb + 4);
                attn_unit<64, true>(tid, lds, Qw, NPROJ, Kb, NPROJ, WSP(bf16_t, WS_VTG) + (size_t)bk * 64 * SEQ, Ow, DM, qoff, t_lo, t_hi, sink[l * 4 + hq] * LOG2E);
              } }
            SUBREPS(2) { PH_PROLOG
              const int per = (512 + G - 1) / G;
              for (int u = vcu * per; u < (vcu + 1) * per && u < 512; ++u)
                conv_unit(tid, lds, WSP(bf16_t, WS_R1), WSP(bf16_t, WS_MIXIN), u, INF(7) + l * 3 * 256, INF(8) + l * 31 * 256, INF(9) + l * 256, INF(10) + l * 256, INF(11) + l * 256);
            }
        }
        SEAM(P + 3);
        if (IN_PH(P + 4)) REPS(4) {
            PH_PROLOG
            pg8::Gemm g{WSP(bf16_t, WS_MIXIN), WSP(bf16_t, WS_WOUT), DM, DM, DM, 0, 0}; pg8::Order S; S.init(NTOK, DM, 1, G, bx);
            EpiOut E{WSP(bf16_t, WS_XBF)};
            pg8::gemm_phase<EpiOut, false, pg8::Order>(tid, lds, nullptr, g, S, E);
        }
        SEAM(P + 4);
        if (IN_PH(P + 5)) REPS(5) {
            { PH_PROLOG
            LAS bf16_t* wr_l = (LAS bf16_t*)lds;
            LAS float* g_l = (LAS float*)(lds + 32768);
            LAS float* b_l = (LAS float*)(lds + 32768 + 4096);
            const float* w_router = INF(16); const float* b_router = INF(17);
            for (int i = tid; i < DM * NE; i += 512) { const int d = i >> 4, e = i & 15; wr_l[(((d >> 5) * 4 + ((d >> 3) & 3)) * 16 + e) * 8 + (d & 7)] = f2bf(w_router[(size_t)l * DM * NE + i]); }
            for (int i = tid; i < DM; i += 512) { g_l[i] = INF(14)[l * DM + i]; b_l[i] = INF(15)[l * DM + i]; }
            __syncthreads();
            const int tk = lane & 15, g4 = lane >> 4;
            const float brt = b_router[l * NE + tk];
            bf16_t* xbf = WSP(bf16_t, WS_XBF); float* aff_t = WSP(float, WS_AFF); unsigned char* xf8 = WSP(unsigned char, WS_XF8);
            for (int m0 = gw * 16; m0 < NTOK; m0 += NGW * 16) {
                bf16_t* xrow = xbf + (size_t)(m0 + tk) * DM + g4 * 8;
                u32x4 xp[32];
#pragma unroll
                for (int s_ = 0; s_ < 32; ++s_) xp[s_] = *(const u32x4*)(xrow + 32 * s_);
                float s1 = 0.f, s2 = 0.f;
#pragma unroll
                for (int s_ = 0; s_ < 32; ++s_) { float v[8]; unpack8(xp[s_], v);
#pragma unroll
                    for (int j = 0; j < 8; ++j) { s1 += v[j]; s2 += v[j] * v[j]; } asm volatile("" : "+v"(s1), "+v"(s2)); }
                s1 += __shfl_xor(s1, 16); s1 += __shfl_xor(s1, 32); s2 += __shfl_xor(s2, 16); s2 += __shfl_xor(s2, 32);
                const float mean = s1 * (1.0f / DM); const float var = fmaxf(s2 * (1.0f / DM) - mean * mean, 0.f);
                const float rstd = 1.0f / sqrtf(var + LN_EPS);
                f32x4 lg = {0.f, 0.f, 0.f, 0.f};
#pragma unroll
                for (int s_ = 0; s_ < 32; ++s_) {
                    asm volatile("" : "+v"(xp[s_]));
                    float v[8]; unpack8(xp[s_], v);
                    const f32x4 ga = *(const LAS f32x4*)(g_l + 32 * s_ + 8 * g4), gb = *(const LAS f32x4*)(g_l + 32 * s_ + 8 * g4 + 4);
                    const f32x4 ba = *(const LAS f32x4*)(b_l + 32 * s_ + 8 * g4), bb_ = *(const LAS f32x4*)(b_l + 32 * s_ + 8 * g4 + 4);
#pragma unroll
                    for (int j = 0; j < 4; ++j) { v[j] = (v[j] - mean) * rstd * ga[j] + ba[j]; v[4 + j] = (v[4 + j] - mean) * rstd * gb[j] + bb_[j]; }
                    const u32x4 o = pack8(v);
                    *(u32x4*)(xrow + 32 * s_) = o;
                    { int w0 = __builtin_amdgcn_cvt_pk_fp8_f32(v[0], v[1], 0, false); w0 = __builtin_amdgcn_cvt_pk_fp8_f32(v[2], v[3], w0, true);
                      int w1 = __builtin_amdgcn_cvt_pk_fp8_f32(v[4], v[5], 0, false); w1 = __builtin_amdgcn_cvt_pk_fp8_f32(v[6], v[7], w1, true);
                      *(u32x2*)(xf8 + (size_t)(m0 + tk) * DM + 32 * s_ + 8 * g4) = (u32x2){(unsigned)w0, (unsigned)w1}; }
                    const bf16x8 wf = *(const LAS bf16x8*)(wr_l + ((s_ * 4 + g4) * 16 + tk) * 8);
                    lg = __builtin_amdgcn_mfma_f32_16x16x32_bf16(__builtin_bit_cast(bf16x8, o), wf, lg, 0, 0, 0);
                    asm volatile("" ::: "memory");
                }
                f32x4 av;
#pragma unroll
                for (int r = 0; r < 4; ++r) {
                    const float lgt = lg[r] + brt; float mx = lgt;
#pragma unroll
                    for (int o = 1; o < 16; o <<= 1) mx = fmaxf(mx, __shfl_xor(mx, o));
                    const float ev = __expf(lgt - mx); float den = ev;
#pragma unroll
                    for (int o = 1; o < 16; o <<= 1) den += __shfl_xor(den, o);
                    av[r] = ev / den;
                }
                { const int mt = m0 + 4 * g4, b = mt / SEQ, sq = mt % SEQ; *(f32x4*)(aff_t + ((size_t)b * NE + tk) * SEQ + sq) = av; }
            }
            __syncthreads();
            }
#ifdef PROBE_CONV
            for (int rc_ = 0; rc_ < 2; ++rc_)
#endif
            { PH_PROLOG
            LAS float* scr = (LAS float*)(lds + wave * 16640);
            constexpr int I_GU = 16 * 32, I_D = 16 * 16;
            const float* w_gate = INF(18); const float* w_up = INF(19); const float* w_down = INF(20);
            for (int it = gw; it < NE * (I_GU + I_D); it += NGW) {
                const int e = it / (I_GU + I_D); int r = it % (I_GU + I_D);
                const size_t wo = ((size_t)l * NE + e) * DM * FF;
                if (r < I_GU) { const int kb = r >> 5, nb = r & 31, n0 = nb * 64, j = n0 >> 8, rr = n0 & 255;
                    const float* src = (rr < 128 ? w_gate + wo + 128 * j + rr : w_up + wo + 128 * j + (rr - 128)) + (size_t)kb * 64 * FF;
                    transpose64_fp8(src, FF, WSP(unsigned char, WS_WGU) + ((size_t)e * 2048 + n0) * DM + kb * 64, DM, rr < 128 ? 32.0f * LOG2E : 32.0f / LOG2E, scr, lane); }
                else if (((NTOK / 256) * (NPROJ / 256)) % G == 0) { r -= I_GU; const int kb = r >> 4, nb = r & 15;
                    transpose64_fp8(w_down + wo + (size_t)kb * 64 * DM + nb * 64, DM, WSP(unsigned char, WS_WD) + ((size_t)e * DM + nb * 64) * FF + kb * 64, FF, 64.0f, scr, lane); }
            }
            __syncthreads();
            if (l + 1 < DEPTH) CONVERT_SMALL(l + 1, 0);
            }
        }
        SEAM(P + 5);
        if (IN_PH(P + 7)) REPS(7) {
            PH_PROLOG
            pg8::PanelOrder S; S.init(bx, 8);
            LAS int* gidx = (LAS int*)(lds + GIDX_OFF);
            LAS float* gate_l = (LAS float*)(lds + GIDX_OFF + 1024);
            {
                LAS unsigned* hist = (LAS unsigned*)lds;
                LAS unsigned* wtot = (LAS unsigned*)(lds + 4096);
                const float* aff_t = WSP(float, WS_AFF); int* slot_of = WSP(int, WS_SLOT);
                const int e = S.e, b = S.pm >> 1, half = S.pm & 1, p = b * NE + e;
                unsigned key[8];
                { const u32x4 a0 = *((const u32x4*)(aff_t + (size_t)p * SEQ) + 2 * tid), a1 = *((const u32x4*)(aff_t + (size_t)p * SEQ) + 2 * tid + 1);
                  key[0] = a0[0]; key[1] = a0[1]; key[2] = a0[2]; key[3] = a0[3]; key[4] = a1[0]; key[5] = a1[1]; key[6] = a1[2]; key[7] = a1[3]; }
                for (int i = tid; i < 1024; i += 512) hist[i] = 0u;
                __syncthreads();
                unsigned prefix = 0u, pmask = 0u, kneed = CAP;
#pragma unroll
                for (int pass = 0; pass < 4; ++pass) {
                    const int shift = 24 - 8 * pass;
                    LAS unsigned* h = hist + pass * 256;
#pragma unroll
                    for (int j = 0; j < 8; ++j) if ((key[j] & pmask) == prefix) atomicAdd((unsigned*)(h + ((key[j] >> shift) & 255u)), 1u);
                    __syncthreads();
                    const u32x4 c = *((const LAS u32x4*)h + lane);
                    const unsigned own = c[0] + c[1] + c[2] + c[3];
                    unsigned suf = own;
#pragma unroll
                    for (int o = 1; o < 64; o <<= 1) { const unsigned t = __shfl_down(suf, o); if (lane + o < 64) suf += t; }
                    unsigned above = suf - own;
                    int found = -1; unsigned knew = 0u;
#pragma unroll
                    for (int q = 3; q >= 0; --q) { if (found < 0 && above < kneed && above + c[q] >= kneed) { found = 4 * lane + q; knew = kneed - above; } above += c[q]; }
                    const unsigned long long bm = __ballot(found >= 0);
                    const int src = __builtin_ctzll(bm);
                    const unsigned d = (unsigned)__builtin_amdgcn_readlane(found, src); kneed = (unsigned)__builtin_amdgcn_readlane((int)knew, src);
                    prefix |= d << shift; pmask |= 255u << shift;
                }
                unsigned ngt = 0u, neq = 0u;
#pragma unroll
                for (int j = 0; j < 8; ++j) { ngt += (key[j] > prefix) ? 1u : 0u; neq += (key[j] == prefix) ? 1u : 0u; }
                unsigned packed = ngt | (neq << 16), inc = packed;
#pragma unroll
                for (int o = 1; o < 64; o <<= 1) { const unsigned t = __shfl_up(inc, o); if (lane >= o) inc += t; }
                if (lane == 63) wtot[wave] = inc;
                __syncthreads();
                unsigned base = 0u;
                for (int w = 0; w < wave; ++w) base += wtot[w];
                unsigned excl = base + inc - packed;
                unsigned rgt = excl & 0xffffu, req = excl >> 16;
                const unsigned cnt_gt = CAP - kneed;
                int so[8];
#pragma unroll
                for (int j = 0; j < 8; ++j) {
                    int slot = -1;
                    if (key[j] > prefix) { slot = (int)rgt; ++rgt; }
                    else if (key[j] == prefix) { if (req < kneed) slot = (int)(cnt_gt + req); ++req; }
                    so[j] = slot;
                    if (slot >= 0 && (slot >> 8) == half) { gidx[slot & 255] = b * SEQ + 8 * tid + j; gate_l[slot & 255] = __uint_as_float(key[j]); }
                }
                if (half == 0) {
                    *((u32x4*)(slot_of + (size_t)p * SEQ) + 2 * tid) = (u32x4){(unsigned)so[0], (unsigned)so[1], (unsigned)so[2], (unsigned)so[3]};
                    *((u32x4*)(slot_of + (size_t)p * SEQ) + 2 * tid + 1) = (u32x4){(unsigned)so[4], (unsigned)so[5], (unsigned)so[6], (unsigned)so[7]};
                }
                __syncthreads();
            }
            pg8::Gemm g{WSP(bf16_t, WS_XF8), WSP(bf16_t, WS_WGU), DM / 2, DM / 2, DM / 2, 0, (long)2048 * (DM / 2), 0x7A7A7A7A, 0x7F7F7F7F};
            EpiGateUp E{WSP(unsigned char, WS_R1)};
            pg8::gemm_phase<EpiGateUp, true, pg8::PanelOrder, 0, true>(tid, lds, gidx, g, S, E);
        }
        if (IN_PH(P + 7)) { asm volatile("s_waitcnt vmcnt(0)" ::: "memory"); __syncthreads();
            __builtin_amdgcn_fence(__ATOMIC_ACQUIRE, "workgroup");
            __syncthreads(); }
        if (IN_PH(P + 8)) REPS(8) {
            PH_PROLOG
            pg8::PanelOrder S; S.init(bx, 4);
            LAS int* hidx = (LAS int*)(lds + GIDX_OFF + 2048);
            for (int r = tid; r < 256; r += 512) hidx[r] = S.e * EROWS + S.pm * 256 + r;
            __syncthreads();
            pg8::Gemm g{WSP(bf16_t, WS_R1), WSP(bf16_t, WS_WD), FF / 2, FF / 2, FF / 2, 0, (long)DM * (FF / 2), 0x79797979, 0x7F7F7F7F};
            EpiDown E{WSP(unsigned char, WS_R2), (const LAS float*)(lds + GIDX_OFF + 1024)};
            pg8::gemm_phase<EpiDown, true, pg8::PanelOrder, 0, true>(tid, lds, hidx, g, S, E);
        }
        SEAM(P + 8);
        if (IN_PH(P + 9)) REPS(9)
#ifdef PROBE_P9F
        for (int r9_ = 0; r9_ < ((l == DEPTH - 1) ? 2 : 1); ++r9_)
#endif
        {
            PH_PROLOG
            const int cg = 32 * (lane >> 4) + (lane & 15);
            float gg[16], bb[16];
            { const float* g2 = INF(21) + l * DM; const float* b2 = INF(22) + l * DM;
#pragma unroll
              for (int j = 0; j < 2; ++j)
#pragma unroll
                for (int i = 0; i < 8; ++i) { gg[8 * j + i] = g2[8 * (cg + 16 * j) + i]; bb[8 * j + i] = b2[8 * (cg + 16 * j) + i]; } }
            const int* slot_of = WSP(int, WS_SLOT); const unsigned char* slab = WSP(unsigned char, WS_R2); bf16_t* xbf = WSP(bf16_t, WS_XBF);
            const bool final_layer = (l == DEPTH - 1);
            for (int m0 = gw * 4; m0 < NTOK; m0 += NGW * 4) {
                const int b = m0 / SEQ, s0 = m0 % SEQ;
                const int sl = slot_of[((size_t)b * NE + (lane & 15)) * SEQ + s0 + (lane >> 4)];
                u32x4 raw[4][2];
#pragma unroll
                for (int t = 0; t < 4; ++t)
#pragma unroll
                    for (int j = 0; j < 2; ++j) raw[t][j] = *((const u32x4*)(xbf + (size_t)(m0 + t) * DM) + cg + 16 * j);
                const unsigned long long bal = __ballot(sl >= 0);
                u32x4 g0[4], g1[4]; unsigned rest[4]; bool h0[4], h1[4];
#pragma unroll
                for (int t = 0; t < 4; ++t) {
                    unsigned mt = (unsigned)(bal >> (16 * t)) & 0xffffu;
                    h0[t] = mt != 0u; const int e0 = h0[t] ? __builtin_ctz(mt) : 0; mt &= mt - 1u;
                    h1[t] = mt != 0u; const int e1 = h1[t] ? __builtin_ctz(mt) : e0; if (h1[t]) mt &= mt - 1u;
                    rest[t] = mt;
                    int s0_ = __builtin_amdgcn_readlane(sl, 16 * t + e0), s1_ = __builtin_amdgcn_readlane(sl, 16 * t + e1);
                    s0_ = s0_ < 0 ? 0 : s0_; s1_ = s1_ < 0 ? 0 : s1_;
                    g0[t] = __builtin_nontemporal_load((const u32x4*)(slab + ((size_t)e0 * EROWS + b * CAP + s0_) * DM) + lane);
                    g1[t] = __builtin_nontemporal_load((const u32x4*)(slab + ((size_t)e1 * EROWS + b * CAP + s1_) * DM) + lane);
                }
#pragma unroll
                for (int t = 0; t < 4; ++t) {
                    const int m = m0 + t;
                    float v[16]; unpack8(raw[t][0], v); unpack8(raw[t][1], v + 8);
#pragma unroll
                    for (int i = 0; i < 16; ++i) v[i] *= ALPHA;
                    if (h0[t]) acc16_fp8(g0[t], v, 1.0f / 64.0f);
                    if (h1[t]) acc16_fp8(g1[t], v, 1.0f / 64.0f);
                    unsigned mt = rest[t];
                    while (mt) {
                        const int e = __builtin_ctz(mt); mt &= mt - 1u;
                        const int se = __builtin_amdgcn_readlane(sl, 16 * t + e);
                        acc16_fp8(*((const u32x4*)(slab + ((size_t)e * EROWS + b * CAP + se) * DM) + lane), v, 1.0f / 64.0f);
                    }
                    ln_row16(v, gg, bb);
                    if (final_layer) {
#pragma unroll
                        for (int j = 0; j < 2; ++j) { f32x4* o = (f32x4*)(xres + (size_t)m * DM) + 2 * (cg + 16 * j);
                            __builtin_nontemporal_store((f32x4){v[8 * j], v[8 * j + 1], v[8 * j + 2], v[8 * j + 3]}, o); __builtin_nontemporal_store((f32x4){v[8 * j + 4], v[8 * j + 5], v[8 * j + 6], v[8 * j + 7]}, o + 1); } }
                    else { *((u32x4*)(xbf + (size_t)m * DM) + cg) = pack8(v); *((u32x4*)(xbf + (size_t)m * DM) + cg + 16) = pack8(v + 8); }
                }
            }
        }
        if (l + 1 < DEPTH) SEAM(P + 9);
    }
}

extern "C" void kernel_launch(void* const* d_in, const int* in_sizes, int n_in, void* d_out, int out_size, void* d_ws, size_t ws_size, hipStream_t stream) {
    static int grid = 0;
    if (grid == 0) {
        if (n_in != 23 || out_size != NTOK * DM || ws_size < WS_END) { fprintf(stderr, "kernel_launch: unexpected problem (n_in %d out %d ws %zu need %zu)\n", n_in, out_size, ws_size, (size_t)WS_END); grid = -1; return; }
        int dev = 0, cus = 0, per_cu = 0;
        (void)hipGetDevice(&dev);
        (void)hipDeviceGetAttribute(&cus, hipDeviceAttributeMultiprocessorCount, dev);
        (void)hipFuncSetAttribute((const void*)fwd_kernel, hipFuncAttributeMaxDynamicSharedMemorySize, LDS_BYTES);
        (void)hipOccupancyMaxActiveBlocksPerMultiprocessor(&per_cu, (const void*)fwd_kernel, 512, LDS_BYTES);
        (void)hipGetLastError();
        grid = 256;
        if (cus != 256 || per_cu < 1) fprintf(stderr, "kernel_launch: built for a 256-CU device with one resident workgroup per CU (cus %d, per_cu %d)\n", cus, per_cu);
        fprintf(stderr, "kernel_launch: cus %d per_cu %d grid %d ws %zu\n", cus, per_cu, grid, ws_size);
    }
    if (grid < 0) return;
    (void)hipMemsetAsync((char*)d_ws + WS_CTL, 0, 32768, stream);
    Args a{};
    for (int i = 0; i < 23; ++i) a.in[i] = d_in[i];
    a.out = (float*)d_out; a.ws = (unsigned char*)d_ws;
    a.ph_lo = 0; a.ph_hi = DEPTH * NPH;
    void* kargs[] = {&a};
    hipError_t e = hipLaunchCooperativeKernel((const void*)fwd_kernel, dim3(grid), dim3(512), kargs, LDS_BYTES, stream);
    if (e != hipSuccess) fprintf(stderr, "cooperative launch failed: %s (grid %d)\n", hipGetErrorString(e), grid);
}
```

Measured before the change: 1.711 ms.

## Overlap weight conversion with barriers, prefetch loads, and trim attention softmax math

Several independent changes ship together. The MoE weight transposition moves out of the router phase into split-barrier seams (SEAM_GU, SEAM_WORK) so it runs while waiting at grid barriers, and its buffer moves into the R2 region. Conv tiles and the final LN/MoE-combine rows are prefetched one iteration ahead. The windowed mask gains early-out block tests, and the FP8 attention row-sum uses a 16x16 MFMA with a one-hot ones matrix instead of a 32x32 one. Other edits use rsq/rcp intrinsics, DPP row reductions in the router softmax, and a compile-time tile order for the GEMMs. The added prefetch registers and the reused buffer regions bring risks of register pressure and aliasing.

New measurement: 1.574 ms. -8.0%, faster.

```diff
diff --git a/kernel.hip b/kernel.hip
--- a/kernel.hip
+++ b/kernel.hip
@@ -37,7 +37,6 @@
 constexpr size_t WS_WUQ = 25 * MiB;
 constexpr size_t WS_WUKV = 25 * MiB + 512 * 1024;
 constexpr size_t WS_WOUT = 26 * MiB;
-constexpr size_t WS_WGU = 28 * MiB;
 constexpr size_t WS_XF8 = 60 * MiB;
 constexpr size_t WS_MIXIN = 28 * MiB;
 constexpr size_t WS_WD = 92 * MiB;
@@ -45,6 +44,7 @@
 constexpr size_t WS_R1 = 188 * MiB;
 constexpr size_t WS_R2 = 332 * MiB;
 constexpr size_t WS_QM = WS_R2, WS_KM = WS_R2 + 24 * MiB, WS_VTM = WS_R2 + 48 * MiB, WS_VTG = WS_R2 + 64 * MiB;
+constexpr size_t WS_WGU = WS_R2 + 72 * MiB;
 constexpr size_t WS_END = 460 * MiB;
 
 constexpr int RING_BYTES = 131072;
@@ -56,6 +56,20 @@
 __device__ __forceinline__ float bf2f(unsigned short h) { return __uint_as_float(((unsigned)h) << 16); }
 __device__ __forceinline__ float bflo(unsigned w) { return __uint_as_float(w << 16); }
 __device__ __forceinline__ float bfhi(unsigned w) { return __uint_as_float(w & 0xffff0000u); }
+__device__ __forceinline__ float row16_max(float v) {
+    v = fmaxf(v, __int_as_float(__builtin_amdgcn_update_dpp(0, __float_as_int(v), 0xB1, 0xF, 0xF, true)));
+    v = fmaxf(v, __int_as_float(__builtin_amdgcn_update_dpp(0, __float_as_int(v), 0x4E, 0xF, 0xF, true)));
+    v = fmaxf(v, __int_as_float(__builtin_amdgcn_update_dpp(0, __float_as_int(v), 0x141, 0xF, 0xF, true)));
+    v = fmaxf(v, __int_as_float(__builtin_amdgcn_update_dpp(0, __float_as_int(v), 0x140, 0xF, 0xF, true)));
+    return v;
+}
+__device__ __forceinline__ float row16_sum(float v) {
+    v += __int_as_float(__builtin_amdgcn_update_dpp(0, __float_as_int(v), 0xB1, 0xF, 0xF, true));
+    v += __int_as_float(__builtin_amdgcn_update_dpp(0, __float_as_int(v), 0x4E, 0xF, 0xF, true));
+    v += __int_as_float(__builtin_amdgcn_update_dpp(0, __float_as_int(v), 0x141, 0xF, 0xF, true));
+    v += __int_as_float(__builtin_amdgcn_update_dpp(0, __float_as_int(v), 0x140, 0xF, 0xF, true));
+    return v;
+}
 __device__ __forceinline__ float wave_sum(float v) {
     v += __int_as_float(__builtin_amdgcn_update_dpp(0, __float_as_int(v), 0xB1, 0xF, 0xF, true));
     v += __int_as_float(__builtin_amdgcn_update_dpp(0, __float_as_int(v), 0x4E, 0xF, 0xF, true));
@@ -81,7 +95,7 @@
     const float mean = wave_sum(s) * (1.0f / DM); float s2 = 0.f;
 #pragma unroll
     for (int i = 0; i < 16; ++i) { v[i] -= mean; s2 += v[i] * v[i]; }
-    const float rstd = 1.0f / sqrtf(wave_sum(s2) * (1.0f / DM) + LN_EPS);
+    const float rstd = __builtin_amdgcn_rsqf(wave_sum(s2) * (1.0f / DM) + LN_EPS);
 #pragma unroll
     for (int i = 0; i < 16; ++i) v[i] = v[i] * rstd * gg[i] + bb[i];
 }
@@ -104,6 +118,19 @@
         const int per = nM * nN; u.e = wgid / per; const int w = wgid % per;
         const int nig = WGM * nN, gid = w / nig, fm = gid * WGM, gsz = (nM - fm) < WGM ? (nM - fm) : WGM;
         u.pm = fm + ((w % nig) % gsz); u.pn = (w % nig) / gsz; return true;
+    }
+};
+
+template <int NN>
+struct OrderT {
+    int G, c;
+    __device__ __forceinline__ void init(int G_, int c_) { G = G_; c = c_; }
+    __device__ __forceinline__ bool next(int i, Unit& u) const {
+        constexpr int nM = NTOK / BM, nwg = nM * NN, q = nwg / NXCD, nig = WGM * NN;
+        static_assert(nwg % NXCD == 0 && nM % WGM == 0, "OrderT: tile counts");
+        const int L = i * G + c; if (L >= nwg) return false;
+        const int w = (L % NXCD) * q + L / NXCD;
+        u.e = 0; u.pm = (w / nig) * WGM + (w % nig) % WGM; u.pn = (w % nig) / WGM; return true;
     }
 };
 
@@ -321,7 +348,7 @@
             for (int m = 0; m < 4; ++m) sqv[ai][m] = *(const f32x4*)(ssq_q + (size_t)(u.pm * 256 + ai * 128 + wr * 64 + m * 16 + fr) * 4);
         EPI_ROWS_BEGIN
             const f32x4 sq = sqv[ai][m];
-            const float rstd = 1.0f / sqrtf((sq[0] + sq[1] + sq[2] + sq[3]) * (1.0f / 256.0f) + RMS_EPS);
+            const float rstd = __builtin_amdgcn_rsqf((sq[0] + sq[1] + sq[2] + sq[3]) * (1.0f / 256.0f) + RMS_EPS);
             const int b = row / SEQ, s_ = row % SEQ;
 #pragma unroll
             for (int bj = 0; bj < 2; ++bj) {
@@ -352,7 +379,7 @@
             for (int m = 0; m < 4; ++m) sqv[ai][m] = *(const f32x4*)(ssq_kv + (size_t)(u.pm * 256 + ai * 128 + wr * 64 + m * 16 + fr) * 4);
         EPI_ROWS_BEGIN
             const f32x4 sq = sqv[ai][m];
-            const float rstd = 1.0f / sqrtf((sq[0] + sq[1] + sq[2] + sq[3]) * (1.0f / 128.0f) + RMS_EPS);
+            const float rstd = __builtin_amdgcn_rsqf((sq[0] + sq[1] + sq[2] + sq[3]) * (1.0f / 128.0f) + RMS_EPS);
             const int b = row / SEQ, s_ = row % SEQ;
 #pragma unroll
             for (int bj = 0; bj < 2; ++bj) {
@@ -465,9 +492,13 @@
       for (int q = 0; q < 4; ++q) vaddr[q] = VBASE + r32 * 128 + (((2 * q + hi) ^ fv) * 16); }
 #define AT_LDK(ko, i) (*(const LAS bf16x8*)(lds + (ko) + (DK == 96 ? kaddr[((i) >> 1) & 1] + 64 * ((i) >> 2) : kaddr[(i) >> 1]) + ((i) & 1) * 32 * KROW))
 #define AT_LDV(dst, vo, j) do { dst = *(const LAS bf16x8*)(lds + (vo) + vaddr[(j) >> 1] + ((j) & 1) * 32 * 128); } while (0)
-#define AT_MASK(X0, X1, t) do { if (WIN) { const int qpos_ = qpos0 + r32, kbase_ = (t) * 64 + 4 * hi; \
-        _Pragma("unroll") for (int r = 0; r < 16; ++r) { const int kp_ = kbase_ + (r & 3) + 8 * (r >> 2); int d0_ = qpos_ - kp_; d0_ = d0_ < 0 ? -d0_ : d0_; int d1_ = qpos_ - kp_ - 32; d1_ = d1_ < 0 ? -d1_ : d1_; \
-            if (d0_ > 128) X0[r] = -INFINITY; if (d1_ > 128) X1[r] = -INFINITY; } } } while (0)
+#define AT_MASK(X0, X1, t) do { if (WIN) { \
+        if (64 * (t) > qpos0 + 159 || 64 * (t) + 63 < qpos0 - 128) {     \
+            _Pragma("unroll") for (int r = 0; r < 16; ++r) { X0[r] = -INFINITY; X1[r] = -INFINITY; } } \
+        else if (!(qpos0 + 31 - 64 * (t) <= 128 && 64 * (t) + 63 - qpos0 <= 128)) {     \
+            const int lo_ = qpos0 + r32 - 128 - ((t) * 64 + 4 * hi);     \
+            _Pragma("unroll") for (int r = 0; r < 16; ++r) { const unsigned u0_ = (unsigned)((r & 3) + 8 * (r >> 2) - lo_); \
+                if (u0_ > 256u) X0[r] = -INFINITY; if (u0_ + 32u > 256u) X1[r] = -INFINITY; } } } } while (0)
 #define AT_HQ(X0, X1, h) do { if ((h) < 8) { X0[2 * ((h) & 7)] = __builtin_amdgcn_exp2f(X0[2 * ((h) & 7)]); X0[2 * ((h) & 7) + 1] = __builtin_amdgcn_exp2f(X0[2 * ((h) & 7) + 1]); pw[0][(h) & 7] = pk2(X0[2 * ((h) & 7)], X0[2 * ((h) & 7) + 1]); } \
         else { X1[2 * ((h) & 7)] = __builtin_amdgcn_exp2f(X1[2 * ((h) & 7)]); X1[2 * ((h) & 7) + 1] = __builtin_amdgcn_exp2f(X1[2 * ((h) & 7) + 1]); pw[1][(h) & 7] = pk2(X1[2 * ((h) & 7)], X1[2 * ((h) & 7) + 1]); } } while (0)
 #define AT_PB(j) __builtin_bit_cast(bf16x8, (u32x4){pw[(j) >> 2][4 * (((j) >> 1) & 1)], pw[(j) >> 2][4 * (((j) >> 1) & 1) + 1], pw[(j) >> 2][4 * (((j) >> 1) & 1) + 2], pw[(j) >> 2][4 * (((j) >> 1) & 1) + 3]})
@@ -553,7 +584,7 @@
 #undef AT_BODY
     { auto rr = __builtin_amdgcn_permlane32_swap(__float_as_uint(l_run), __float_as_uint(l_run), false, false); l_run = __uint_as_float(rr[0]) + __uint_as_float(rr[1]); }
     if (WIN) l_run += __builtin_amdgcn_exp2f(sink_l2 - m_ref);
-    const float inv = 1.0f / l_run;
+    const float inv = __builtin_amdgcn_rcpf(l_run);
     int lane2 = lane; asm volatile("" : "+v"(lane2));
     bf16_t* op = Ow + (size_t)(lane2 & 31) * ostride + 4 * (lane2 >> 5);
 #pragma unroll
@@ -597,18 +628,28 @@
             pw[(h) >> 1] = __builtin_amdgcn_cvt_pk_fp8_f32(X0[2 * (h)], X0[2 * (h) + 1], pw[(h) >> 1], ((h) & 1) != 0); } \
         else { X1[2 * ((h) - 8)] = __builtin_amdgcn_exp2f(X1[2 * ((h) - 8)]); X1[2 * ((h) - 8) + 1] = __builtin_amdgcn_exp2f(X1[2 * ((h) - 8) + 1]); \
             pw[4 + (((h) - 8) >> 1)] = __builtin_amdgcn_cvt_pk_fp8_f32(X1[2 * ((h) - 8)], X1[2 * ((h) - 8) + 1], pw[4 + (((h) - 8) >> 1)], ((h) & 1) != 0); } } while (0)
+#define F8_HQ2(X0, X1, h) do { \
+        if ((h) < 8) { X0[2 * (h)] = __builtin_amdgcn_exp2f(X0[2 * (h)]); X0[2 * (h) + 1] = __builtin_amdgcn_exp2f(X0[2 * (h) + 1]); X0[2 * (h) + 2] = __builtin_amdgcn_exp2f(X0[2 * (h) + 2]); X0[2 * (h) + 3] = __builtin_amdgcn_exp2f(X0[2 * (h) + 3]); \
+            asm volatile("" : "+v"(X0[2 * (h)]), "+v"(X0[2 * (h) + 1]), "+v"(X0[2 * (h) + 2]), "+v"(X0[2 * (h) + 3])); \
+            pw[(h) >> 1] = __builtin_amdgcn_cvt_pk_fp8_f32(X0[2 * (h)], X0[2 * (h) + 1], pw[(h) >> 1], false); pw[(h) >> 1] = __builtin_amdgcn_cvt_pk_fp8_f32(X0[2 * (h) + 2], X0[2 * (h) + 3], pw[(h) >> 1], true); } \
+        else { X1[2 * ((h) - 8)] = __builtin_amdgcn_exp2f(X1[2 * ((h) - 8)]); X1[2 * ((h) - 8) + 1] = __builtin_amdgcn_exp2f(X1[2 * ((h) - 8) + 1]); X1[2 * ((h) - 8) + 2] = __builtin_amdgcn_exp2f(X1[2 * ((h) - 8) + 2]); X1[2 * ((h) - 8) + 3] = __builtin_amdgcn_exp2f(X1[2 * ((h) - 8) + 3]); \
+            asm volatile("" : "+v"(X1[2 * ((h) - 8)]), "+v"(X1[2 * ((h) - 8) + 1]), "+v"(X1[2 * ((h) - 8) + 2]), "+v"(X1[2 * ((h) - 8) + 3])); \
+            pw[4 + (((h) - 8) >> 1)] = __builtin_amdgcn_cvt_pk_fp8_f32(X1[2 * ((h) - 8)], X1[2 * ((h) - 8) + 1], pw[4 + (((h) - 8) >> 1)], false); \
+            pw[4 + (((h) - 8) >> 1)] = __builtin_amdgcn_cvt_pk_fp8_f32(X1[2 * ((h) - 8) + 2], X1[2 * ((h) - 8) + 3], pw[4 + (((h) - 8) >> 1)], true); } } while (0)
     float m_ref = 0.f;
-    f32x16 ot0 = f32x16{}, ot1 = f32x16{}, lacc = f32x16{};
+    f32x16 ot0 = f32x16{}, ot1 = f32x16{};
+    f32x4 lacc = {0.f, 0.f, 0.f, 0.f};
     f32x16 pA0, pA1, pB0, pB1, negm;
     int pw[8] = {0, 0, 0, 0, 0, 0, 0, 0};
-    const v8i_t ones8 = {0x38383838, 0x38383838, 0x38383838, 0x38383838, 0x38383838, 0x38383838, 0x38383838, 0x38383838};
+    const int o1_ = (((lane & 15) == 0 && ((lane >> 4) & 1) == 0) || ((lane & 15) == 1 && ((lane >> 4) & 1) == 1)) ? 0x38383838 : 0;
+    const v8i_t ones8 = {o1_, o1_, o1_, o1_, o1_, o1_, o1_, o1_};
 #define F8_PIN(V) asm volatile("" : "+v"(V))
 #define F8_REGION_A(X0, X1, N0, N1, vo) do { \
         SBAR(); \
-        N0 = F8_MMA(kf00, q0, negm, SQ); F8_PIN(N0); F8_HQ(X0, X1, 0); F8_HQ(X0, X1, 1); F8_HQ(X0, X1, 2); F8_HQ(X0, X1, 3); SBAR(); \
-        N1 = F8_MMA(kf10, q0, negm, SQ); F8_PIN(N1); vf0 = F8_LDV(vo, 0); F8_HQ(X0, X1, 4); F8_HQ(X0, X1, 5); F8_HQ(X0, X1, 6); F8_HQ(X0, X1, 7); SBAR(); \
-        N0 = F8_MMA(kf01, q1, N0, SQ); F8_PIN(N0); vf1 = F8_LDV(vo, 1); F8_HQ(X0, X1, 8); F8_HQ(X0, X1, 9); F8_HQ(X0, X1, 10); F8_HQ(X0, X1, 11); SBAR(); \
-        N1 = F8_MMA(kf11, q1, N1, SQ); F8_PIN(N1); F8_HQ(X0, X1, 12); F8_HQ(X0, X1, 13); F8_HQ(X0, X1, 14); F8_HQ(X0, X1, 15); SBAR(); } while (0)
+        N0 = F8_MMA(kf00, q0, negm, SQ); F8_PIN(N0); F8_HQ2(X0, X1, 0); F8_HQ2(X0, X1, 2); SBAR(); \
+        N1 = F8_MMA(kf10, q0, negm, SQ); F8_PIN(N1); vf0 = F8_LDV(vo, 0); F8_HQ2(X0, X1, 4); F8_HQ2(X0, X1, 6); SBAR(); \
+        N0 = F8_MMA(kf01, q1, N0, SQ); F8_PIN(N0); vf1 = F8_LDV(vo, 1); F8_HQ2(X0, X1, 8); F8_HQ2(X0, X1, 10); SBAR(); \
+        N1 = F8_MMA(kf11, q1, N1, SQ); F8_PIN(N1); F8_HQ2(X0, X1, 12); F8_HQ2(X0, X1, 14); SBAR(); } while (0)
 #define F8_REGION_B(X0, X1, N0, N1, DOMAX, kn) do { const v8i_t pb_ = (v8i_t){pw[0], pw[1], pw[2], pw[3], pw[4], pw[5], pw[6], pw[7]}; \
         ot0 = F8_MMA(vf0, pb_, ot0, 0x7F7F7F7F); F8_PIN(ot0); \
         kf00 = F8_LDK(kn, 0, 0); kf10 = F8_LDK(kn, 1, 0); \
@@ -622,7 +663,7 @@
             _Pragma("unroll") for (int r = 8; r < 16; r += 4) { mxa = fmaxf(fmaxf(mxa, N0[r]), N0[r + 1]); mxb = fmaxf(fmaxf(mxb, N0[r + 2]), N0[r + 3]); mxa = fmaxf(fmaxf(mxa, N1[r]), N1[r + 1]); mxb = fmaxf(fmaxf(mxb, N1[r + 2]), N1[r + 3]); } \
             asm volatile("" : "+v"(mxa), "+v"(mxb)); } \
         SBAR(); \
-        lacc = F8_MMA(ones8, pb_, lacc, 0x7F7F7F7F); F8_PIN(lacc); } while (0)
+        lacc = __builtin_amdgcn_mfma_scale_f32_16x16x128_f8f6f4(ones8, pb_, lacc, 0, 0, 0, 0x7F7F7F7F, 0, 0x7F7F7F7F); F8_PIN(lacc); } while (0)
 #define F8_RM_FINISH(rm) do { rm = fmaxf(mxa, mxb); auto rr_ = __builtin_amdgcn_permlane32_swap(__float_as_uint(rm), __float_as_uint(rm), false, false); rm = fmaxf(__uint_as_float(rr_[0]), __uint_as_float(rr_[1])); } while (0)
 #define F8_ROT() do { const int t_ = s0; s0 = s1; s1 = s2; s2 = t_; } while (0)
 #define F8_BODY(X0, X1, N0, N1, T) do { float mxa = 0.f, mxb = 0.f, rm_; v8i_t vf0, vf1; \
@@ -631,7 +672,8 @@
         F8_REGION_B(X0, X1, N0, N1, true, s2 * KT); \
         F8_RM_FINISH(rm_); \
         if (__any(rm_ > THR)) { const float dl_ = fmaxf(rm_ - BIAS, 0.f); m_ref += dl_; const float f_ = __builtin_amdgcn_exp2f(-dl_); \
-            _Pragma("unroll") for (int r = 0; r < 16; ++r) { N0[r] -= dl_; N1[r] -= dl_; ot0[r] *= f_; ot1[r] *= f_; lacc[r] *= f_; negm[r] = -m_ref; } } \
+            lacc[0] *= f_; lacc[1] *= __shfl(f_, (lane + 16) & 63);     \
+            _Pragma("unroll") for (int r = 0; r < 16; ++r) { N0[r] -= dl_; N1[r] -= dl_; ot0[r] *= f_; ot1[r] *= f_; negm[r] = -m_ref; } } \
         F8_WAITBAR(NP); F8_ROT(); } while (0)
     int s0 = 0, s1 = 1, s2 = 2;
     v8i_t kf00, kf10, kf01, kf11;
@@ -670,13 +712,15 @@
 #undef F8_LDK
 #undef F8_LDV
 #undef F8_HQ
+#undef F8_HQ2
 #undef F8_REGION_A
 #undef F8_PIN
 #undef F8_REGION_B
 #undef F8_RM_FINISH
 #undef F8_ROT
 #undef F8_BODY
-    const float inv = 1.0f / lacc[0];
+    const float ls0_ = __shfl(lacc[0], lane & 15), ls1_ = __shfl(lacc[1], lane & 15);
+    const float inv = __builtin_amdgcn_rcpf((lane & 16) ? ls1_ : ls0_);
     int lane2 = lane; asm volatile("" : "+v"(lane2));
     bf16_t* op = Ow + (size_t)(lane2 & 31) * ostride + 4 * (lane2 >> 5);
 #pragma unroll
@@ -685,22 +729,25 @@
         *(u32x2*)(op + 32 + 8 * g) = (u32x2){pk2(ot1[4 * g] * inv, ot1[4 * g + 1] * inv), pk2(ot1[4 * g + 2] * inv, ot1[4 * g + 3] * inv)}; }
 }
 
+__device__ __forceinline__ void conv_load_u(const bf16_t* proj, int tile, int tid, u32x4 (&av)[6]) {
+    const int t0 = tile * 64, s0 = t0 % SEQ;
+#pragma unroll
+    for (int q = 0; q < 6; ++q) { const int it = tid + q * 512; const int r = it >> 5, ch = (it & 31) * 8; const int sp = s0 - 15 + r;
+        av[q] = (u32x4){0, 0, 0, 0};
+        if (it < 94 * 32 && sp >= 0 && sp < SEQ) av[q] = *(const u32x4*)(proj + (size_t)(t0 - 15 + r) * NPROJ + PC_CFA + ch); }
+}
 __device__ __forceinline__ void conv_unit(const int tid, LAS unsigned char* lds, const bf16_t* proj, bf16_t* mixin, int tile,
-                                          const float* sconv_w, const float* cconv_w, const float* cconv_b, const float* cnorm_g, const float* cnorm_b) {
+                                          const float* sconv_w, const float* cconv_w, const float* cconv_b, const float* cnorm_g, const float* cnorm_b, u32x4 (&av)[6], int next_tile) {
     const int lane = tid & 63, wave = tid >> 6;
     const int t0 = tile * 64;
     const int s0 = t0 % SEQ;
     LAS bf16_t* ul = (LAS bf16_t*)lds;
     LAS float* vl = (LAS float*)(lds + 94 * 256 * 2);
     {
-        u32x4 av[6];
-#pragma unroll
-        for (int q = 0; q < 6; ++q) { const int it = tid + q * 512; const int r = it >> 5, ch = (it & 31) * 8; const int sp = s0 - 15 + r;
-            av[q] = (u32x4){0, 0, 0, 0};
-            if (it < 94 * 32 && sp >= 0 && sp < SEQ) av[q] = *(const u32x4*)(proj + (size_t)(t0 - 15 + r) * NPROJ + PC_CFA + ch); }
 #pragma unroll
         for (int q = 0; q < 6; ++q) { const int it = tid + q * 512; const int r = it >> 5, ch = (it & 31) * 8;
             if (it < 94 * 32) *(LAS u32x4*)(ul + r * 256 + ch) = av[q]; }
+        if (next_tile >= 0) conv_load_u(proj, next_tile, tid, av);
     }
 #pragma unroll
     for (int qq = 0; qq < 2; ++qq) {
@@ -749,13 +796,14 @@
     __syncthreads();
     {
         const f32x4 gg = *(const f32x4*)(cnorm_g + lane * 4), bb = *(const f32x4*)(cnorm_b + lane * 4);
+#pragma unroll
         for (int tt = 0; tt < 8; ++tt) {
             const int t = wave * 8 + tt;
             f32x4 v = *(const LAS f32x4*)(vl + t * 256 + lane * 4);
             const float mean = wave_sum(v[0] + v[1] + v[2] + v[3]) * (1.0f / 256.0f);
             v = v - mean;
             const float var = wave_sum(v[0] * v[0] + v[1] * v[1] + v[2] * v[2] + v[3] * v[3]) * (1.0f / 256.0f);
-            const float rstd = 1.0f / sqrtf(var + LN_EPS);
+            const float rstd = __builtin_amdgcn_rsqf(var + LN_EPS);
             f32x4 y = v * rstd * gg + bb;
 #pragma unroll
             for (int j = 0; j < 4; ++j) y[j] = y[j] * fast_sigmoid(y[j]);
@@ -857,32 +905,30 @@
     }
     nloc = mine > 0u ? mine : 1u; nx = cnt > 0u ? cnt : 1u;
 }
+__device__ __forceinline__ unsigned xcd_arrive(unsigned* bar, volatile LAS unsigned* st) {
+    __builtin_amdgcn_s_waitcnt(0);
+    const unsigned x = xb_xcc_id();
+    unsigned nloc = st[0], nx = st[1];
+    if (nloc == 0u) { xcd_barrier_complete(bar, x, nloc, nx); st[0] = nloc; st[1] = nx; }
+    const unsigned old = xb_add(&bar[XB_XSUB(x)], 1u);
+    const unsigned gen = old / nloc;
+    if (old + 1u == (gen + 1u) * nloc) {
+        __builtin_amdgcn_fence(__ATOMIC_RELEASE, "agent");
+        asm volatile("s_waitcnt vmcnt(0)" ::: "memory");
+        (void)xb_add(&bar[XB_TOP], 1u);
+    }
+    return (gen + 1u) * nx;
+}
+__device__ __forceinline__ void xcd_wait(unsigned* bar, unsigned target) {
+    XB_SPIN(xb_ld(&bar[XB_TOP]) < target, bar);
+    __builtin_amdgcn_fence(__ATOMIC_ACQUIRE, "agent");
+    asm volatile("s_waitcnt vmcnt(0)" ::: "memory");
+}
 __device__ __forceinline__ void xcd_barrier(unsigned* bar, volatile LAS unsigned* st) {
     asm volatile("" : "+s"(bar));
     asm volatile("s_waitcnt vmcnt(0)" ::: "memory");
     __syncthreads();
-    if (threadIdx.x == 0) {
-        __builtin_amdgcn_s_waitcnt(0);
-        const unsigned x = xb_xcc_id();
-        unsigned nloc = st[0], nx = st[1];
-        if (nloc == 0u) { xcd_barrier_complete(bar, x, nloc, nx); st[0] = nloc; st[1] = nx; }
-        __builtin_amdgcn_fence(__ATOMIC_RELEASE, "agent"); asm volatile("s_waitcnt vmcnt(0)" ::: "memory");
-        const unsigned old = xb_add(&bar[XB_XSUB(x)], 1u);
-        const unsigned gen = old / nloc;
-        if (old + 1u == (gen + 1u) * nloc) {
-            __builtin_amdgcn_fence(__ATOMIC_RELEASE, "agent");
-            asm volatile("s_waitcnt vmcnt(0)" ::: "memory");
-            (void)xb_add(&bar[XB_TOP], 1u);
-            XB_SPIN(xb_ld(&bar[XB_TOP]) < (gen + 1u) * nx, bar);
-            __builtin_amdgcn_fence(__ATOMIC_ACQUIRE, "agent");
-            xb_add(&bar[XB_XGEN(x)], 1u);
-            asm volatile("s_waitcnt vmcnt(0)" ::: "memory");
-        } else {
-            XB_SPIN(xb_ld(&bar[XB_XGEN(x)]) == gen, bar);
-            __builtin_amdgcn_fence(__ATOMIC_ACQUIRE, "agent");
-            asm volatile("s_waitcnt vmcnt(0)" ::: "memory");
-        }
-    }
+    if (threadIdx.x == 0) { const unsigned tg = xcd_arrive(bar, st); xcd_wait(bar, tg); }
     __syncthreads();
 }
 
@@ -922,6 +968,29 @@
 #endif
 #define SUBREPS(i) for (int r2_ = 0; r2_ < ((PROBE_SUB == (i)) ? 2 : 1); ++r2_)
 #define SEAM(k) do { if (IN_PH(k) && IN_PH((k) + 1)) GRID_SYNC(); } while (0)
+#define SEAM_WORK(k, WORK) do { if (IN_PH(k) && IN_PH((k) + 1)) { \
+        unsigned* bar_ = (unsigned*)args.ws + 4096; asm volatile("" : "+s"(bar_)); \
+        asm volatile("s_waitcnt vmcnt(0)" ::: "memory"); __syncthreads(); \
+        if (threadIdx.x == 0) xb_st[2] = xcd_arrive(bar_, xb_st); \
+        { WORK } \
+        asm volatile("" : "+s"(bar_)); \
+        if (threadIdx.x == 0) xcd_wait(bar_, xb_st[2]); \
+        __syncthreads(); } } while (0)
+#define SEAM_GU(k, q) SEAM_GUX(k, q, )
+#define SEAM_GUX(k, q, EXTRA) do { if (IN_PH(k) && IN_PH((k) + 1)) { \
+        unsigned* bar_ = (unsigned*)args.ws + 4096; asm volatile("" : "+s"(bar_)); \
+        asm volatile("s_waitcnt vmcnt(0)" ::: "memory"); __syncthreads(); \
+        if (threadIdx.x == 0) xb_st[2] = xcd_arrive(bar_, xb_st); \
+        { PH_PROLOG \
+          LAS float* scr = (LAS float*)(lds + wave * 16640); \
+          const int it = (q) * NGW + gw, e = it >> 9, r = it & 511, kb = r >> 5, nb = r & 31, n0 = nb * 64, j = n0 >> 8, rr = n0 & 255; \
+          if (it < NE * 512) { const size_t wo = ((size_t)l * NE + e) * DM * FF; \
+            const float* src = (rr < 128 ? INF(18) + wo + 128 * j + rr : INF(19) + wo + 128 * j + (rr - 128)) + (size_t)kb * 64 * FF; \
+            transpose64_fp8(src, FF, WSP(unsigned char, WS_WGU) + ((size_t)e * 2048 + n0) * DM + kb * 64, DM, rr < 128 ? 32.0f * LOG2E : 32.0f / LOG2E, scr, lane); } \
+          EXTRA } \
+        asm volatile("" : "+s"(bar_)); \
+        if (threadIdx.x == 0) xcd_wait(bar_, xb_st[2]); \
+        __syncthreads(); } } while (0)
 
 #define CONVERT_SMALL(lw, scr_off) do { LAS float* scr = (LAS float*)(lds + (scr_off) + wave * 8448); \
             constexpr int I_IN = 16 * 72, I_UQ = 4 * 16, I_UKV = 2 * 16, I_OUT = 16 * 32; \
@@ -944,7 +1013,8 @@
                 __syncthreads();
                 for (int i = bx * 512 + tid; i < NTOK * 48; i += G * 512) {
                     const int t = i / 48, j = i % 48; const float a = (float)positions[t] * inv_l[j];
-                    float sn, cs; sincosf(a, &sn, &cs);
+                    double rv_ = (double)a * 0.15915494309189535; rv_ -= __builtin_rint(rv_);
+                    const float rf_ = (float)rv_, sn = __builtin_amdgcn_sinf(rf_), cs = __builtin_amdgcn_cosf(rf_);
                     if (j < 16) { cosA[t * 16 + j] = cs; sinA[t * 16 + j] = sn; } else { cosD[t * 32 + j - 16] = cs; sinD[t * 32 + j - 16] = sn; }
                 }
                 const float* x_in = INF(0); bf16_t* xbf = WSP(bf16_t, WS_XBF);
@@ -967,9 +1037,9 @@
         const int P = l * NPH;
         if (IN_PH(P + 1)) REPS(1) {
             PH_PROLOG
-            pg8::Gemm g{WSP(bf16_t, WS_XBF), WSP(bf16_t, WS_WIN), DM, DM, DM, 0, 0}; pg8::Order S; S.init(NTOK, NPROJ, 1, G, bx);
+            pg8::Gemm g{WSP(bf16_t, WS_XBF), WSP(bf16_t, WS_WIN), DM, DM, DM, 0, 0}; pg8::OrderT<NPROJ / 256> S; S.init(G, bx);
             EpiProj E{WSP(bf16_t, WS_R1), WSP(float, WS_SSQQ), WSP(float, WS_SSQKV), WSP(unsigned char, WS_KM), WSP(bf16_t, WS_VTG), WSP(float, WS_COSA), WSP(float, WS_SINA), WSP(float, WS_COSD), WSP(float, WS_SIND)};
-            pg8::gemm_phase<EpiProj, false, pg8::Order>(tid, lds, nullptr, g, S, E);
+            pg8::gemm_phase<EpiProj, false, pg8::OrderT<NPROJ / 256>>(tid, lds, nullptr, g, S, E);
             {
                 const int nwg = (NTOK / 256) * (NPROJ / 256), nfull = nwg % G;
                 if (nfull != 0 && bx >= nfull) {
@@ -984,16 +1054,16 @@
                 }
             }
         }
-        SEAM(P + 1);
+        SEAM_GU(P + 1, 0);
         if (IN_PH(P + 2)) REPS(2) {
             { PH_PROLOG
-              pg8::Gemm g{WSP(bf16_t, WS_R1) + PC_QLAT, WSP(bf16_t, WS_WUQ), NPROJ, 256, 256, 0, 0}; pg8::Order S; S.init(NTOK, 512, 1, G, bx);
-              EpiQup E{WSP(unsigned char, WS_QM), WSP(float, WS_SSQQ), WSP(float, WS_COSA), WSP(float, WS_SINA)}; pg8::gemm_phase<EpiQup, false, pg8::Order>(tid, lds, nullptr, g, S, E); }
+              pg8::Gemm g{WSP(bf16_t, WS_R1) + PC_QLAT, WSP(bf16_t, WS_WUQ), NPROJ, 256, 256, 0, 0}; pg8::OrderT<2> S; S.init(G, bx);
+              EpiQup E{WSP(unsigned char, WS_QM), WSP(float, WS_SSQQ), WSP(float, WS_COSA), WSP(float, WS_SINA)}; pg8::gemm_phase<EpiQup, false, pg8::OrderT<2>>(tid, lds, nullptr, g, S, E); }
             { PH_PROLOG
-              pg8::Gemm g{WSP(bf16_t, WS_R1) + PC_KVLAT, WSP(bf16_t, WS_WUKV), NPROJ, 128, 128, 0, 0}; pg8::Order S; S.init(NTOK, 512, 1, G, bx);
-              EpiKVup E{WSP(unsigned char, WS_KM), WSP(unsigned char, WS_VTM), WSP(float, WS_SSQKV)}; pg8::gemm_phase<EpiKVup, false, pg8::Order>(tid, lds, nullptr, g, S, E); }
+              pg8::Gemm g{WSP(bf16_t, WS_R1) + PC_KVLAT, WSP(bf16_t, WS_WUKV), NPROJ, 128, 128, 0, 0}; pg8::OrderT<2> S; S.init(G, bx);
+              EpiKVup E{WSP(unsigned char, WS_KM), WSP(unsigned char, WS_VTM), WSP(float, WS_SSQKV)}; pg8::gemm_phase<EpiKVup, false, pg8::OrderT<2>>(tid, lds, nullptr, g, S, E); }
         }
-        SEAM(P + 2);
+        SEAM_GU(P + 2, 1);
         if (IN_PH(P + 3)) REPS(3) {
             SUBREPS(0) { PH_PROLOG
               const int per = (512 + G - 1) / G;
@@ -1018,27 +1088,28 @@
               } }
             SUBREPS(2) { PH_PROLOG
               const int per = (512 + G - 1) / G;
+              u32x4 av[6]; conv_load_u(WSP(bf16_t, WS_R1), vcu * per, tid, av);
               for (int u = vcu * per; u < (vcu + 1) * per && u < 512; ++u)
-                conv_unit(tid, lds, WSP(bf16_t, WS_R1), WSP(bf16_t, WS_MIXIN), u, INF(7) + l * 3 * 256, INF(8) + l * 31 * 256, INF(9) + l * 256, INF(10) + l * 256, INF(11) + l * 256);
+                conv_unit(tid, lds, WSP(bf16_t, WS_R1), WSP(bf16_t, WS_MIXIN), u, INF(7) + l * 3 * 256, INF(8) + l * 31 * 256, INF(9) + l * 256, INF(10) + l * 256, INF(11) + l * 256, av, (u + 1 < (vcu + 1) * per && u + 1 < 512) ? u + 1 : -1);
             }
         }
-        SEAM(P + 3);
+        SEAM_GU(P + 3, 2);
         if (IN_PH(P + 4)) REPS(4) {
             PH_PROLOG
-            pg8::Gemm g{WSP(bf16_t, WS_MIXIN), WSP(bf16_t, WS_WOUT), DM, DM, DM, 0, 0}; pg8::Order S; S.init(NTOK, DM, 1, G, bx);
+            pg8::Gemm g{WSP(bf16_t, WS_MIXIN), WSP(bf16_t, WS_WOUT), DM, DM, DM, 0, 0}; pg8::OrderT<4> S; S.init(G, bx);
             EpiOut E{WSP(bf16_t, WS_XBF)};
-            pg8::gemm_phase<EpiOut, false, pg8::Order>(tid, lds, nullptr, g, S, E);
+            pg8::gemm_phase<EpiOut, false, pg8::OrderT<4>>(tid, lds, nullptr, g, S, E);
         }
-        SEAM(P + 4);
+        SEAM_GUX(P + 4, 3, { __syncthreads();
+            LAS bf16_t* wr_l = (LAS bf16_t*)lds; LAS float* g_l = (LAS float*)(lds + 32768); LAS float* b_l = (LAS float*)(lds + 32768 + 4096); const float* w_router = INF(16);
+            for (int i = tid; i < DM * NE; i += 512) { const int d = i >> 4; const int e2 = i & 15; wr_l[(((d >> 5) * 4 + ((d >> 3) & 3)) * 16 + e2) * 8 + (d & 7)] = f2bf(w_router[(size_t)l * DM * NE + i]); }
+            for (int i = tid; i < DM; i += 512) { g_l[i] = INF(14)[l * DM + i]; b_l[i] = INF(15)[l * DM + i]; } });
         if (IN_PH(P + 5)) REPS(5) {
             { PH_PROLOG
             LAS bf16_t* wr_l = (LAS bf16_t*)lds;
             LAS float* g_l = (LAS float*)(lds + 32768);
             LAS float* b_l = (LAS float*)(lds + 32768 + 4096);
-            const float* w_router = INF(16); const float* b_router = INF(17);
-            for (int i = tid; i < DM * NE; i += 512) { const int d = i >> 4, e = i & 15; wr_l[(((d >> 5) * 4 + ((d >> 3) & 3)) * 16 + e) * 8 + (d & 7)] = f2bf(w_router[(size_t)l * DM * NE + i]); }
-            for (int i = tid; i < DM; i += 512) { g_l[i] = INF(14)[l * DM + i]; b_l[i] = INF(15)[l * DM + i]; }
-            __syncthreads();
+            const float* b_router = INF(17);
             const int tk = lane & 15, g4 = lane >> 4;
             const float brt = b_router[l * NE + tk];
             bf16_t* xbf = WSP(bf16_t, WS_XBF); float* aff_t = WSP(float, WS_AFF); unsigned char* xf8 = WSP(unsigned char, WS_XF8);
@@ -1054,7 +1125,7 @@
                     for (int j = 0; j < 8; ++j) { s1 += v[j]; s2 += v[j] * v[j]; } asm volatile("" : "+v"(s1), "+v"(s2)); }
                 s1 += __shfl_xor(s1, 16); s1 += __shfl_xor(s1, 32); s2 += __shfl_xor(s2, 16); s2 += __shfl_xor(s2, 32);
                 const float mean = s1 * (1.0f / DM); const float var = fmaxf(s2 * (1.0f / DM) - mean * mean, 0.f);
-                const float rstd = 1.0f / sqrtf(var + LN_EPS);
+                const float rstd = __builtin_amdgcn_rsqf(var + LN_EPS);
                 f32x4 lg = {0.f, 0.f, 0.f, 0.f};
 #pragma unroll
                 for (int s_ = 0; s_ < 32; ++s_) {
@@ -1076,39 +1147,16 @@
                 f32x4 av;
 #pragma unroll
                 for (int r = 0; r < 4; ++r) {
-                    const float lgt = lg[r] + brt; float mx = lgt;
-#pragma unroll
-                    for (int o = 1; o < 16; o <<= 1) mx = fmaxf(mx, __shfl_xor(mx, o));
-                    const float ev = __expf(lgt - mx); float den = ev;
-#pragma unroll
-                    for (int o = 1; o < 16; o <<= 1) den += __shfl_xor(den, o);
-                    av[r] = ev / den;
+                    const float lgt = lg[r] + brt; const float mx = row16_max(lgt);
+                    const float ev = __expf(lgt - mx); const float den = row16_sum(ev);
+                    av[r] = ev * __builtin_amdgcn_rcpf(den);
                 }
                 { const int mt = m0 + 4 * g4, b = mt / SEQ, sq = mt % SEQ; *(f32x4*)(aff_t + ((size_t)b * NE + tk) * SEQ + sq) = av; }
             }
             __syncthreads();
             }
-#ifdef PROBE_CONV
-            for (int rc_ = 0; rc_ < 2; ++rc_)
-#endif
-            { PH_PROLOG
-            LAS float* scr = (LAS float*)(lds + wave * 16640);
-            constexpr int I_GU = 16 * 32, I_D = 16 * 16;
-            const float* w_gate = INF(18); const float* w_up = INF(19); const float* w_down = INF(20);
-            for (int it = gw; it < NE * (I_GU + I_D); it += NGW) {
-                const int e = it / (I_GU + I_D); int r = it % (I_GU + I_D);
-                const size_t wo = ((size_t)l * NE + e) * DM * FF;
-                if (r < I_GU) { const int kb = r >> 5, nb = r & 31, n0 = nb * 64, j = n0 >> 8, rr = n0 & 255;
-                    const float* src = (rr < 128 ? w_gate + wo + 128 * j + rr : w_up + wo + 128 * j + (rr - 128)) + (size_t)kb * 64 * FF;
-                    transpose64_fp8(src, FF, WSP(unsigned char, WS_WGU) + ((size_t)e * 2048 + n0) * DM + kb * 64, DM, rr < 128 ? 32.0f * LOG2E : 32.0f / LOG2E, scr, lane); }
-                else if (((NTOK / 256) * (NPROJ / 256)) % G == 0) { r -= I_GU; const int kb = r >> 4, nb = r & 15;
-                    transpose64_fp8(w_down + wo + (size_t)kb * 64 * DM + nb * 64, DM, WSP(unsigned char, WS_WD) + ((size_t)e * DM + nb * 64) * FF + kb * 64, FF, 64.0f, scr, lane); }
-            }
-            __syncthreads();
-            if (l + 1 < DEPTH) CONVERT_SMALL(l + 1, 0);
-            }
         }
-        SEAM(P + 5);
+        SEAM_WORK(P + 5, if (l + 1 < DEPTH) { PH_PROLOG CONVERT_SMALL(l + 1, 0); });
         if (IN_PH(P + 7)) REPS(7) {
             PH_PROLOG
             pg8::PanelOrder S; S.init(bx, 8);
@@ -1207,14 +1255,20 @@
                 for (int i = 0; i < 8; ++i) { gg[8 * j + i] = g2[8 * (cg + 16 * j) + i]; bb[8 * j + i] = b2[8 * (cg + 16 * j) + i]; } }
             const int* slot_of = WSP(int, WS_SLOT); const unsigned char* slab = WSP(unsigned char, WS_R2); bf16_t* xbf = WSP(bf16_t, WS_XBF);
             const bool final_layer = (l == DEPTH - 1);
+            int sl_n; u32x4 raw_n[4][2];
+            { const int m0 = gw * 4, b = m0 / SEQ, s0 = m0 % SEQ; sl_n = slot_of[((size_t)b * NE + (lane & 15)) * SEQ + s0 + (lane >> 4)];
+#pragma unroll
+              for (int t = 0; t < 4; ++t)
+#pragma unroll
+                  for (int j = 0; j < 2; ++j) raw_n[t][j] = *((const u32x4*)(xbf + (size_t)(m0 + t) * DM) + cg + 16 * j); }
             for (int m0 = gw * 4; m0 < NTOK; m0 += NGW * 4) {
                 const int b = m0 / SEQ, s0 = m0 % SEQ;
-                const int sl = slot_of[((size_t)b * NE + (lane & 15)) * SEQ + s0 + (lane >> 4)];
+                const int sl = sl_n;
                 u32x4 raw[4][2];
 #pragma unroll
                 for (int t = 0; t < 4; ++t)
 #pragma unroll
-                    for (int j = 0; j < 2; ++j) raw[t][j] = *((const u32x4*)(xbf + (size_t)(m0 + t) * DM) + cg + 16 * j);
+                    for (int j = 0; j < 2; ++j) raw[t][j] = raw_n[t][j];
                 const unsigned long long bal = __ballot(sl >= 0);
                 u32x4 g0[4], g1[4]; unsigned rest[4]; bool h0[4], h1[4];
 #pragma unroll
@@ -1228,6 +1282,12 @@
                     g0[t] = __builtin_nontemporal_load((const u32x4*)(slab + ((size_t)e0 * EROWS + b * CAP + s0_) * DM) + lane);
                     g1[t] = __builtin_nontemporal_load((const u32x4*)(slab + ((size_t)e1 * EROWS + b * CAP + s1_) * DM) + lane);
                 }
+                { const int m1 = m0 + NGW * 4;
+                  if (m1 < NTOK) { const int b1 = m1 / SEQ, s1 = m1 % SEQ; sl_n = slot_of[((size_t)b1 * NE + (lane & 15)) * SEQ + s1 + (lane >> 4)];
+#pragma unroll
+                    for (int t = 0; t < 4; ++t)
+#pragma unroll
+                        for (int j = 0; j < 2; ++j) raw_n[t][j] = *((const u32x4*)(xbf + (size_t)(m1 + t) * DM) + cg + 16 * j); } }
 #pragma unroll
                 for (int t = 0; t < 4; ++t) {
                     const int m = m0 + t;
```
